# Performance work log

Measured on AMD Instinct MI355X. Metric: run time of the kernel, lower is better.

## Reference

```python
"""Hybrid streaming-encoder trunk: DEPTH pre-norm residual layers, each with a parallel-head-group token mixer
(forgetting attention heads + chunked spatial-gating MLP channel groups sharing one input projection and one
output projection) followed by a dense SwiGLU FFN, then a final RMSNorm.

Inputs:  x (BATCH, SEQ, D_MODEL) float32 plus per-layer parameters stacked along a leading DEPTH axis.
Output:  (BATCH, SEQ, D_MODEL) float32.
"""
import jax, jax.numpy as jnp
from jax import lax

D_MODEL = 1024
BATCH = 1
SEQ = 16384
DEPTH = 4

CHUNK = 64
Q_BLOCK = 128
SGU_CHUNK = 128
HEAD_DIM = 64
D_ATTN = D_MODEL // 2
N_ATTN_HEADS = D_ATTN // HEAD_DIM
D_SGU = D_MODEL // 2
SGU_GROUP_DIM = 64
N_SGU_GROUPS = D_SGU // SGU_GROUP_DIM
D_MIX = D_ATTN + D_SGU
D_IN = 3 * D_ATTN + N_ATTN_HEADS + 2 * D_SGU
D_FF = -(-8 * D_MODEL // (3 * 256)) * 256
EPS = 1e-6


def rms_norm(x, g):
    xf = x.astype(jnp.float32)
    y = xf * lax.rsqrt(jnp.mean(xf * xf, axis=-1, keepdims=True) + EPS)
    return (y * g.astype(jnp.float32)).astype(x.dtype)


def layer_norm(x, g, b):
    xf = x.astype(jnp.float32)
    mu = jnp.mean(xf, axis=-1, keepdims=True)
    xc = xf - mu
    y = xc * lax.rsqrt(jnp.mean(xc * xc, axis=-1, keepdims=True) + EPS)
    return (y * g.astype(jnp.float32) + b.astype(jnp.float32)).astype(x.dtype)


def forgetting_attention(q, k, v, log_f):
    """FoX attention. q,k,v: (B,S,H,Dh); log_f: (B,S,H) float32 log forget gates.
    logit[t,s] = q_t.k_s/sqrt(Dh) + c[t] - c[s], c = cumsum(log f), frame-causal (s <= t).
    Swept over 128-query blocks. Returns (B,S,H*Dh)."""
    B, S, H, Dh = q.shape
    nb = S // Q_BLOCK
    c_bhs = jnp.cumsum(log_f, axis=1).transpose(0, 2, 1)
    q_blocks = q.reshape(B, nb, Q_BLOCK, H, Dh).transpose(1, 0, 2, 3, 4)
    cq_blocks = c_bhs.reshape(B, H, nb, Q_BLOCK).transpose(2, 0, 1, 3)
    starts = jnp.arange(nb, dtype=jnp.int32) * Q_BLOCK
    key_pos = jnp.arange(S, dtype=jnp.int32)
    scale = Dh ** -0.5

    def one_block(args):
        qb, cqb, start = args
        s = jnp.einsum('bqhd,bkhd->bhqk', qb, k).astype(jnp.float32) * scale
        s = s + cqb[..., :, None] - c_bhs[..., None, :]
        q_pos = start + jnp.arange(Q_BLOCK, dtype=jnp.int32)
        causal = key_pos[None, :] <= q_pos[:, None]
        s = jnp.where(causal, s, -jnp.inf)
        p = jax.nn.softmax(s, axis=-1).astype(v.dtype)
        return jnp.einsum('bhqk,bkhd->bqhd', p, v)

    out = lax.map(one_block, (q_blocks, cq_blocks, starts))
    return out.transpose(1, 0, 2, 3, 4).reshape(B, S, H * Dh)


def spatial_gating(z, ln_g, ln_b, w_s, b_s):
    """gMLP spatial gating unit over 128-position chunks, chunk-causal mask.
    z: (B,S,2*D_SGU) after GELU; w_s: (G,128,128); b_s: (G,128). Returns (B,S,D_SGU)."""
    B, S, _ = z.shape
    zu, zv = jnp.split(z, 2, axis=-1)
    zv = layer_norm(zv, ln_g, ln_b)
    nc = S // SGU_CHUNK
    zv = zv.reshape(B, nc, SGU_CHUNK, N_SGU_GROUPS, SGU_GROUP_DIM)
    pos = jnp.arange(SGU_CHUNK, dtype=jnp.int32) // CHUNK
    mask = (pos[None, :] <= pos[:, None]).astype(w_s.dtype)
    w = w_s * mask[None]
    mixed = jnp.einsum('gij,bcjgd->bcigd', w, zv) + b_s.T[None, None, :, :, None]
    return zu * mixed.reshape(B, S, D_SGU)


def setup_inputs(seed: int = 0) -> dict:
    key = jax.random.key(seed)
    ks = jax.random.split(key, 14)
    f32 = jnp.float32
    nrm = lambda k, shape, s: jax.random.normal(k, shape, f32) * s
    head_bias = jnp.linspace(1.0, 5.0, N_ATTN_HEADS, dtype=f32)
    return {
        'x': jax.random.normal(ks[0], (BATCH, SEQ, D_MODEL), f32),
        'mix_norm_g': 1.0 + nrm(ks[1], (DEPTH, D_MODEL), 0.05),
        'w_in': nrm(ks[2], (DEPTH, D_MODEL, D_IN), D_MODEL ** -0.5),
        'b_f': head_bias[None, :] + nrm(ks[3], (DEPTH, N_ATTN_HEADS), 0.1),
        'sgu_ln_g': 1.0 + nrm(ks[4], (DEPTH, D_SGU), 0.05),
        'sgu_ln_b': nrm(ks[5], (DEPTH, D_SGU), 0.02),
        'w_s': nrm(ks[6], (DEPTH, N_SGU_GROUPS, SGU_CHUNK, SGU_CHUNK), 0.5 * SGU_CHUNK ** -0.5),
        'b_s': 1.0 + nrm(ks[7], (DEPTH, N_SGU_GROUPS, SGU_CHUNK), 0.1),
        'out_norm_g': 1.0 + nrm(ks[8], (DEPTH, D_MIX), 0.05),
        'w_out': nrm(ks[9], (DEPTH, D_MIX, D_MODEL), D_MIX ** -0.5),
        'ffn_norm_g': 1.0 + nrm(ks[10], (DEPTH, D_MODEL), 0.05),
        'w_gate_up': nrm(ks[11], (DEPTH, D_MODEL, 2 * D_FF), D_MODEL ** -0.5),
        'w_down': nrm(ks[12], (DEPTH, D_FF, D_MODEL), D_FF ** -0.5),
        'final_norm_g': 1.0 + nrm(ks[13], (D_MODEL,), 0.05),
    }


def reference(x, mix_norm_g, w_in, b_f, sgu_ln_g, sgu_ln_b, w_s, b_s, out_norm_g, w_out,
              ffn_norm_g, w_gate_up, w_down, final_norm_g):
    B, S, _ = x.shape
    for l in range(DEPTH):
        xn = rms_norm(x, mix_norm_g[l])
        h = xn @ w_in[l]
        q, k, v, f_logit, z = jnp.split(
            h, [D_ATTN, 2 * D_ATTN, 3 * D_ATTN, 3 * D_ATTN + N_ATTN_HEADS], axis=-1)
        q = q.reshape(B, S, N_ATTN_HEADS, HEAD_DIM)
        k = k.reshape(B, S, N_ATTN_HEADS, HEAD_DIM)
        v = v.reshape(B, S, N_ATTN_HEADS, HEAD_DIM)
        log_f = jax.nn.log_sigmoid(f_logit.astype(jnp.float32) + b_f[l].astype(jnp.float32))
        attn = forgetting_attention(q, k, v, log_f)
        sgu = spatial_gating(jax.nn.gelu(z, approximate=False),
                             sgu_ln_g[l], sgu_ln_b[l], w_s[l], b_s[l])
        merged = jnp.concatenate(
            [rms_norm(attn, out_norm_g[l, :D_ATTN]), rms_norm(sgu, out_norm_g[l, D_ATTN:])], axis=-1)
        x = x + merged @ w_out[l]
        xn = rms_norm(x, ffn_norm_g[l])
        gate, up = jnp.split(xn @ w_gate_up[l], 2, axis=-1)
        x = x + (jax.nn.silu(gate) * up) @ w_down[l]
    return rms_norm(x, final_norm_g)
```

## Files before the change

kernel.hip:

```cpp
#define MK_MULTI 0
#include <hip/hip_runtime.h>
#include <hip/hip_cooperative_groups.h>
#include <cstdio>
#include <cstdint>
namespace pg8 {
#define PG8_LAS __attribute__((address_space(3)))
typedef unsigned short bf16_t;
typedef short bf16x8 __attribute__((ext_vector_type(8)));
typedef float f32x4 __attribute__((ext_vector_type(4)));
typedef unsigned u32x4 __attribute__((ext_vector_type(4)));
constexpr int BM = 256, BK = 64, HALF = 128, HTB = HALF * BK * 2  , STAGE_BYTES = 8 * HTB, NXCD = 8, WGM = 8;

__host__ __device__ __forceinline__ int lds_byte(int r, int c) { const int st = (r >> 4) * 2 + (c >> 5), rr = r & 15, cc = c & 31, ob = rr * 64 + cc * 2; return st * 1024 + (ob ^ (((ob >> 9) & 1) << 5)); }
__host__ __device__ __forceinline__ void stage_rc(int b, int& R, int& C) { const int st = b / 1024, sb = b % 1024, swz = sb ^ (((sb >> 9) & 1) << 5); R = (st >> 1) * 16 + swz / 64; C = (st & 1) * 32 + (swz % 64) / 2; }
__host__ __device__ __forceinline__ int perm32(int rho) { const int n = rho >> 4, i = rho & 15; return 8 * (i >> 2) + 4 * n + (i & 3); }

struct Unit { int pm, pn; };
struct Gemm { const bf16_t* A; const bf16_t* Bt; int M, N, K; };

struct StaticOrder {
    int nM, nN, nwg, G, c;
    __host__ __device__ void init(int M, int N, int G_, int c_) { nM = M / BM; nN = N / BM; nwg = nM * nN; G = G_; c = c_; }
    __host__ __device__ bool next(int i, Unit& u) const {
        const long L = (long)i * G + c; if (L >= nwg) return false;
        int wgid = (int)L; { const int q = nwg / NXCD, r = nwg % NXCD, xcd = wgid % NXCD, off = wgid / NXCD; wgid = (xcd < r ? xcd * (q + 1) : r * (q + 1) + (xcd - r) * q) + off; }
        const int nig = WGM * nN, gid = wgid / nig, fm = gid * WGM, gsz = (nM - fm) < WGM ? (nM - fm) : WGM;
        u.pm = fm + ((wgid % nig) % gsz); u.pn = (wgid % nig) / gsz; return true;
    }
    __device__ __forceinline__ void a_ready(const Unit&) const {}
    __device__ __forceinline__ void done(const Unit&) const {}
};

__device__ __forceinline__ unsigned cvt_pk_bf16(float lo, float hi) { unsigned r; asm volatile("v_cvt_pk_bf16_f32 %0, %1, %2" : "=v"(r) : "v"(lo), "v"(hi)); return r; }
typedef float f32x2 __attribute__((ext_vector_type(2)));
__device__ __forceinline__ f32x2 gelu_pk(f32x2 v) {
    const f32x2 av = __builtin_elementwise_abs(v), d = av * 0.2316418882f + 1.0f;
    f32x2 t; t.x = __builtin_amdgcn_rcpf(d.x); t.y = __builtin_amdgcn_rcpf(d.y);
    f32x2 q = t * 0.5307027145f + (-0.7265760135f); q = q * t + 0.7107068705f; q = q * t + (-0.142248368f); q = q * t + 0.127414796f; q = q * t;
    const f32x2 s = (v * v) * (-0.72134752044f);
    f32x2 e; e.x = __builtin_amdgcn_exp2f(s.x); e.y = __builtin_amdgcn_exp2f(s.y);
    const f32x2 m = v * (q * e), r = v - m;
    f32x2 o; o.x = v.x < 0.f ? m.x : r.x; o.y = v.y < 0.f ? m.y : r.y; return o;
}
constexpr float C2Q = 0.125f * 1.4426950408889634f;
struct EpiInProj {
    static constexpr bool PERM = true, AFTER_DRAIN = false;
    bf16_t* O; size_t split_stride; const float* rstd; unsigned* kmax;
    __device__ __forceinline__ void operator()(const f32x4 (&acc)[2][2][4][2], const Unit& u, int wr, int wc, int fr, int fq) const {
        const int t = u.pn >> 1; float kmx[2] = {0.f, 0.f}; bf16_t* base = O + (size_t)t * split_stride;
        const int row0 = u.pm * BM + wr * 64 + fr, col0 = (u.pn & 1) * 256 + wc * 32 + 8 * fq;
        const float s0 = (t == 0) ? C2Q : 1.0f;
#pragma unroll
        for (int ai = 0; ai < 2; ++ai)
#pragma unroll
            for (int m = 0; m < 4; ++m) { const int row = row0 + ai * HALF + m * 16; const float rs = rstd[row] * s0; bf16_t* rowp = base + (size_t)row * 512 + col0;
#pragma unroll
                for (int bj = 0; bj < 2; ++bj) { f32x4 v0 = acc[ai][bj][m][0] * rs, v1 = acc[ai][bj][m][1] * rs;
                    if (t == 1) { const f32x4 q0 = v0 * v0, q1 = v1 * v1; float sq = ((q0[0] + q0[1]) + (q0[2] + q0[3])) + ((q1[0] + q1[1]) + (q1[2] + q1[3])); sq += __shfl_xor(sq, 16); sq += __shfl_xor(sq, 32); kmx[bj] = fmaxf(kmx[bj], sq); }
                    if (t >= 3) { f32x2 a = gelu_pk((f32x2){v0[0], v0[1]}), b = gelu_pk((f32x2){v0[2], v0[3]}), c = gelu_pk((f32x2){v1[0], v1[1]}), d = gelu_pk((f32x2){v1[2], v1[3]});
                        v0 = (f32x4){a.x, a.y, b.x, b.y}; v1 = (f32x4){c.x, c.y, d.x, d.y}; }
                    u32x4 w; w.x = cvt_pk_bf16(v0[0], v0[1]); w.y = cvt_pk_bf16(v0[2], v0[3]); w.z = cvt_pk_bf16(v1[0], v1[1]); w.w = cvt_pk_bf16(v1[2], v1[3]);
                    *(u32x4*)(rowp + bj * HALF) = w; } }
        if (t == 1) {
#pragma unroll
            for (int bj = 0; bj < 2; ++bj) { float v = kmx[bj]; v = fmaxf(v, __shfl_xor(v, 1)); v = fmaxf(v, __shfl_xor(v, 2)); v = fmaxf(v, __shfl_xor(v, 4)); v = fmaxf(v, __shfl_xor(v, 8));
                if (fr == 0 && fq == 0) atomicMax(kmax + ((u.pn & 1) * 4 + bj * 2 + (wc >> 1)) * 2 + (wc & 1), __float_as_uint(v)); } }
    }
};
struct EpiResid {
    static constexpr bool PERM = false, AFTER_DRAIN = false;
    const float* base; float* out;
    __device__ __forceinline__ void operator()(const f32x4 (&acc)[2][2][4][2], const Unit& u, int wr, int wc, int fr, int fq) const {
        const int col0 = u.pn * BM + wc * 32 + 4 * fq;
#pragma unroll
        for (int ai = 0; ai < 2; ++ai)
#pragma unroll
            for (int m = 0; m < 4; ++m) { const size_t off = (size_t)(u.pm * BM + ai * HALF + wr * 64 + m * 16 + fr) * 1024 + col0;
#pragma unroll
                for (int bj = 0; bj < 2; ++bj)
#pragma unroll
                    for (int n = 0; n < 2; ++n) { const f32x4 b = *(const f32x4*)(base + off + bj * HALF + n * 16); *(f32x4*)(out + off + bj * HALF + n * 16) = b + acc[ai][bj][m][n]; } }
    }
};
struct EpiSwiGLU {
    static constexpr bool PERM = true, AFTER_DRAIN = false;
    bf16_t* H; const float* rstd;
    __device__ __forceinline__ void operator()(const f32x4 (&acc)[2][2][4][2], const Unit& u, int wr, int wc, int fr, int fq) const {
        const int row0 = u.pm * BM + wr * 64 + fr, col0 = u.pn * 128 + wc * 32 + 8 * fq;
#pragma unroll
        for (int ai = 0; ai < 2; ++ai)
#pragma unroll
            for (int m = 0; m < 4; ++m) { const int row = row0 + ai * HALF + m * 16; const float rs = rstd[row];
                float hv[8];
#pragma unroll
                for (int n = 0; n < 2; ++n)
#pragma unroll
                    for (int e = 0; e < 4; ++e) { const float g = acc[ai][0][m][n][e] * rs, up = acc[ai][1][m][n][e] * rs;
                        const float sg = __builtin_amdgcn_rcpf(1.0f + __builtin_amdgcn_exp2f(-1.4426950408889634f * g)); hv[n * 4 + e] = g * sg * up; }
                u32x4 w; w.x = cvt_pk_bf16(hv[0], hv[1]); w.y = cvt_pk_bf16(hv[2], hv[3]); w.z = cvt_pk_bf16(hv[4], hv[5]); w.w = cvt_pk_bf16(hv[6], hv[7]);
                *(u32x4*)(H + (size_t)row * 2816 + col0) = w; }
    }
};
template <class Epi, class Sched, bool ALIGN_EPI = false, bool SP2 = false>
__device__ __forceinline__ void gemm_phase(PG8_LAS unsigned char* lds, const Gemm g, const Sched& S, const Epi& E) {
    int tid = threadIdx.x; asm volatile("" : "+v"(tid));
    const int wid = __builtin_amdgcn_readfirstlane(tid >> 6), lane = tid & 63, wr = wid >> 2, wc = wid & 3, fr = lane & 15, fq = lane >> 4;
    const int K = g.K, nt = K / BK;
    unsigned voffA[2], voffB[2];
#pragma unroll
    for (int i = 0; i < 2; ++i) { int R, C; stage_rc(tid * 16 + i * 8192, R, C); const int Rb = Epi::PERM ? ((R & ~31) + perm32(R & 31)) : R;
        voffA[i] = (unsigned)(R * K + C) * 2u; voffB[i] = (unsigned)(Rb * K + C) * 2u; }
    const size_t kstep = (size_t)(BK * 2);
    const size_t hstep = (size_t)HALF * K * 2;
    const size_t tstep = 2 * hstep;
    const unsigned ldsw = (unsigned)wid * 1024u;
    const int aoff = lds_byte(wr * 64 + fr, fq * 8), boff = lds_byte(wc * 32 + fr, fq * 8);
#define PG8_SA(b, h) (((b) * 2 + (h)) * HTB)
#define PG8_SB(b, h) ((4 + (b) * 2 + (h)) * HTB)
#define PG8_STAGE(bufoff, gbase, voff) do { _Pragma("unroll") for (int _i = 0; _i < 2; ++_i) \
        __builtin_amdgcn_global_load_lds((const unsigned*)((const char*)(gbase) + (voff)[_i]), (PG8_LAS unsigned*)(lds + (bufoff) + ldsw + _i * 8192), 16, 0, 0); } while (0)
#define PG8_LDA(dst, b, h) do { _Pragma("unroll") for (int m = 0; m < 4; ++m) _Pragma("unroll") for (int k = 0; k < 2; ++k) dst[m][k] = *(const PG8_LAS bf16x8*)(lds + PG8_SA(b, h) + aoff + m * 2048 + k * 1024); } while (0)
#define PG8_LDB(dst, b, h) do { _Pragma("unroll") for (int n = 0; n < 2; ++n) _Pragma("unroll") for (int k = 0; k < 2; ++k) dst[n][k] = *(const PG8_LAS bf16x8*)(lds + PG8_SB(b, h) + boff + n * 2048 + k * 1024); } while (0)
#define PG8_MMA(ai, bj, At, Bt) do { __builtin_amdgcn_s_setprio(1); _Pragma("unroll") for (int m = 0; m < 4; ++m) _Pragma("unroll") for (int n = 0; n < 2; ++n) _Pragma("unroll") for (int k = 0; k < 2; ++k) \
        acc[ai][bj][m][n] = __builtin_amdgcn_mfma_f32_16x16x32_bf16(Bt[n][k], At[m][k], acc[ai][bj][m][n], 0, 0, 0); __builtin_amdgcn_s_setprio(0); } while (0)
#define PG8_WAIT_V(n) asm volatile("s_waitcnt vmcnt(" #n ")" ::: "memory")
#define PG8_WAIT_L(n) asm volatile("s_waitcnt lgkmcnt(" #n ")" ::: "memory")
#define PG8_BAR __builtin_amdgcn_s_barrier()
#define PG8_SCHED __builtin_amdgcn_sched_barrier(0)
    Unit cur, nxt; int ui = 0;
    if (!S.next(0, cur)) return;
    f32x4 acc[2][2][4][2];
#pragma unroll
    for (int a = 0; a < 2; ++a)
#pragma unroll
        for (int b = 0; b < 2; ++b)
#pragma unroll
            for (int m = 0; m < 4; ++m)
#pragma unroll
                for (int n = 0; n < 2; ++n) acc[a][b][m][n] = (f32x4){0.f, 0.f, 0.f, 0.f};
    bf16x8 At[4][2], B0[2][2], B1[2][2];
    const char* cA = (const char*)g.A + (size_t)cur.pm * tstep; const char* cB = (const char*)g.Bt + (size_t)cur.pn * tstep;
    S.a_ready(cur);
    if constexpr (SP2) {
        PG8_STAGE(PG8_SB(0, 0), cB, voffB); PG8_STAGE(PG8_SB(0, 1), cB + hstep, voffB); PG8_STAGE(PG8_SA(0, 0), cA, voffA); PG8_STAGE(PG8_SA(0, 1), cA + hstep, voffA);
        if (wr == 1) PG8_BAR;
        PG8_WAIT_V(2); PG8_BAR;
        PG8_STAGE(PG8_SB(1, 0), cB + kstep, voffB); PG8_STAGE(PG8_SA(1, 0), cA + kstep, voffA); PG8_STAGE(PG8_SB(1, 1), cB + hstep + kstep, voffB);
        PG8_WAIT_V(6); PG8_BAR;
    } else {
        PG8_STAGE(PG8_SB(0, 0), cB, voffB); PG8_STAGE(PG8_SA(0, 0), cA, voffA); PG8_STAGE(PG8_SB(0, 1), cB + hstep, voffB); PG8_STAGE(PG8_SA(0, 1), cA + hstep, voffA);
        if (wr == 1) PG8_BAR;
        PG8_WAIT_V(4); PG8_BAR;
        PG8_STAGE(PG8_SB(1, 0), cB + kstep, voffB); PG8_STAGE(PG8_SA(1, 0), cA + kstep, voffA); PG8_STAGE(PG8_SB(1, 1), cB + hstep + kstep, voffB);
        PG8_WAIT_V(6); PG8_BAR;
    }
    for (;;) {
        const bool has_next = S.next(ui + 1, nxt);
        const char* nA = has_next ? (const char*)g.A + (size_t)nxt.pm * tstep : cA; const char* nB = has_next ? (const char*)g.Bt + (size_t)nxt.pn * tstep : cB;
        for (int t = 0; t < nt; t += 2) {
            const bool last = (t == nt - 2);
            const char* a1 = cA + (size_t)(t + 1) * kstep;
            const char* a2 = last ? nA : cA + (size_t)(t + 2) * kstep; const char* b2 = last ? nB : cB + (size_t)(t + 2) * kstep;
            const char* a3 = a2 + kstep; const char* b3 = b2 + kstep;
            if (last && has_next) S.a_ready(nxt);
            if constexpr (SP2) {
            PG8_LDB(B0, 0, 0); PG8_LDB(B1, 0, 1); PG8_SCHED; PG8_LDA(At, 0, 0); PG8_STAGE(PG8_SA(1, 1), a1 + hstep, voffA);
            PG8_WAIT_V(8); PG8_WAIT_L(0); PG8_BAR; PG8_MMA(0, 0, At, B0); PG8_MMA(0, 1, At, B1); PG8_BAR; PG8_SCHED;
            PG8_LDA(At, 0, 1); PG8_STAGE(PG8_SB(0, 0), b2, voffB); PG8_STAGE(PG8_SB(0, 1), b2 + hstep, voffB); PG8_STAGE(PG8_SA(0, 0), a2, voffA);
            PG8_WAIT_V(8); PG8_WAIT_L(0); PG8_BAR; PG8_MMA(1, 0, At, B0); PG8_MMA(1, 1, At, B1); PG8_BAR; PG8_SCHED;
            PG8_LDB(B0, 1, 0); PG8_LDB(B1, 1, 1); PG8_SCHED; PG8_LDA(At, 1, 0); PG8_STAGE(PG8_SA(0, 1), a2 + hstep, voffA);
            PG8_WAIT_V(8); PG8_WAIT_L(0); PG8_BAR; PG8_MMA(0, 0, At, B0); PG8_MMA(0, 1, At, B1); PG8_BAR; PG8_SCHED;
            PG8_LDA(At, 1, 1); PG8_STAGE(PG8_SB(1, 0), b3, voffB); PG8_STAGE(PG8_SB(1, 1), b3 + hstep, voffB); PG8_STAGE(PG8_SA(1, 0), a3, voffA);
            PG8_WAIT_V(8); PG8_WAIT_L(0); PG8_BAR; PG8_MMA(1, 0, At, B0); PG8_MMA(1, 1, At, B1); PG8_BAR; PG8_SCHED;
            } else {
            PG8_LDB(B0, 0, 0); PG8_SCHED; PG8_LDA(At, 0, 0); PG8_STAGE(PG8_SA(1, 1), a1 + hstep, voffA);
            PG8_WAIT_L(8); PG8_BAR; PG8_WAIT_L(0); PG8_MMA(0, 0, At, B0); PG8_BAR; PG8_SCHED;
            PG8_LDB(B1, 0, 1); PG8_STAGE(PG8_SB(0, 0), b2, voffB);
            PG8_BAR; PG8_WAIT_L(0); PG8_MMA(0, 1, At, B1); PG8_BAR;
            PG8_LDA(At, 0, 1); PG8_STAGE(PG8_SA(0, 0), a2, voffA);
            PG8_BAR; PG8_WAIT_L(0); PG8_MMA(1, 0, At, B0); PG8_BAR; PG8_SCHED;
            PG8_STAGE(PG8_SB(0, 1), b2 + hstep, voffB);
            PG8_WAIT_V(6); PG8_BAR; PG8_MMA(1, 1, At, B1); PG8_BAR;
            PG8_LDB(B0, 1, 0); PG8_SCHED; PG8_LDA(At, 1, 0); PG8_STAGE(PG8_SA(0, 1), a2 + hstep, voffA);
            PG8_WAIT_L(8); PG8_BAR; PG8_WAIT_L(0); PG8_MMA(0, 0, At, B0); PG8_BAR; PG8_SCHED;
            PG8_LDB(B1, 1, 1); PG8_STAGE(PG8_SB(1, 0), b3, voffB);
            PG8_BAR; PG8_WAIT_L(0); PG8_MMA(0, 1, At, B1); PG8_BAR;
            PG8_LDA(At, 1, 1); PG8_STAGE(PG8_SA(1, 0), a3, voffA);
            PG8_BAR; PG8_WAIT_L(0); PG8_MMA(1, 0, At, B0); PG8_BAR; PG8_SCHED;
            PG8_STAGE(PG8_SB(1, 1), b3 + hstep, voffB);
            PG8_WAIT_V(6); PG8_BAR; PG8_MMA(1, 1, At, B1); PG8_BAR;
            }
        }
        if constexpr (ALIGN_EPI) { if (wr == 0) PG8_BAR; }
        if constexpr (!Epi::AFTER_DRAIN) { E(acc, cur, wr, wc, fr, fq); S.done(cur); }
        if (!has_next) break;
#pragma unroll
        for (int a = 0; a < 2; ++a)
#pragma unroll
            for (int b = 0; b < 2; ++b)
#pragma unroll
                for (int m = 0; m < 4; ++m)
#pragma unroll
                    for (int n = 0; n < 2; ++n) acc[a][b][m][n] = (f32x4){0.f, 0.f, 0.f, 0.f};
        cur = nxt; cA = nA; cB = nB; ++ui;
        if constexpr (ALIGN_EPI) { if (wr == 1) PG8_BAR; }
    }
    PG8_WAIT_V(0);
    if constexpr (!ALIGN_EPI) { if (wr == 0) PG8_BAR; }
    PG8_BAR;
    if constexpr (Epi::AFTER_DRAIN) { E.fused(acc, cur, wr, wc, fr, fq, lds, wid, lane); S.done(cur); }
#undef PG8_SA
#undef PG8_SB
#undef PG8_STAGE
#undef PG8_LDA
#undef PG8_LDB
#undef PG8_MMA
#undef PG8_WAIT_V
#undef PG8_WAIT_L
#undef PG8_BAR
#undef PG8_SCHED
}
}
#include <hip/hip_bf16.h>
#include <cmath>
namespace attn_body {
using bf16=__hip_bfloat16;
using bf16x8=__attribute__((ext_vector_type(8)))short;
using s16x4=__attribute__((ext_vector_type(4)))short;
using f32x16=__attribute__((ext_vector_type(16)))float;
using u32x4=__attribute__((ext_vector_type(4)))unsigned;
constexpr int BATCH=1,NHEAD=8,SEQ=16384,D=64,DM=NHEAD*D;
constexpr int NW=8,QBLK=32,QB=QBLK*NW,KVBLK=64,NQB=SEQ/QB;
constexpr int ATTN_PITCH=DM, ATTN_UNIT_ROWS=QB;
__device__ __forceinline__ int crow(int r,int hi){return (r&3)+8*(r>>2)+4*hi;}
#define SBAR() __builtin_amdgcn_sched_barrier(0)
__device__ __forceinline__ void cmask(f32x16&p0,f32x16&p1,int jb,int qrel,int hi){
  const float NEG=-INFINITY; int kb=64*jb+4*hi;
  #pragma unroll
  for(int r=0;r<16;++r){int kv=kb+(r&3)+8*(r>>2); if(kv>qrel)p0[r]=NEG; if(kv+32>qrel)p1[r]=NEG;}
}

constexpr int NSLOT=3, SLOTB=8192;
constexpr int LDS_K=0, LDS_V=NSLOT*SLOTB, LDS_WS=2*NSLOT*SLOTB, LDS_OST=LDS_WS+NW*64*4, LDS_BYTES=LDS_OST+NW*4096;
constexpr float C2=0.125f*1.4426950408889634f;
__device__ __forceinline__ void glds16(const void*gsrc,unsigned lds_dst){unsigned keep;
  asm volatile("s_mov_b32 %0, m0\n\ts_mov_b32 m0, %2\n\ts_nop 0\n\tglobal_load_lds_dwordx4 %1, off\n\ts_mov_b32 m0, %0":"=&s"(keep):"v"(gsrc),"s"(lds_dst):"memory");}
__device__ __forceinline__ float max3f(float a,float b,float c){float r;asm("v_max3_f32 %0, %1, %2, %3":"=v"(r):"v"(a),"v"(b),"v"(c));return r;}
__device__ __forceinline__ float max2f(float a,float b){float r;asm("v_max_f32_e32 %0, %1, %2":"=v"(r):"v"(a),"v"(b));return r;}
__device__ __forceinline__ float fadd_s(float a,float b){float r;asm("v_add_f32_e32 %0, %1, %2":"=v"(r):"v"(a),"v"(b));return r;}
__device__ __forceinline__ float fsub_s(float a,float b){float r;asm("v_sub_f32_e32 %0, %1, %2":"=v"(r):"v"(a),"v"(b));return r;}
typedef float f32x2_t __attribute__((ext_vector_type(2))); typedef __bf16 bf16x2_t __attribute__((ext_vector_type(2)));
__device__ __forceinline__ unsigned cvtpk_s(float lo,float hi){f32x2_t v={lo,hi};bf16x2_t b=__builtin_convertvector(v,bf16x2_t);return __builtin_bit_cast(unsigned,b);}
#define WAIT_BAR(N) asm volatile("s_waitcnt vmcnt(" #N ") lgkmcnt(0)\n\ts_barrier":::"memory")

__device__ __forceinline__ void qkt(f32x16&p0,f32x16&p1,const char*Kslot,const bf16x8*qr,const f32x16&negm,int r32,int hi){
  const char*kb=Kslot+hi*1024+r32*16;
  #pragma unroll
  for(int d0=0;d0<4;++d0){
    const bf16x8 b0=*reinterpret_cast<const bf16x8*>(kb+d0*2048);
    const bf16x8 b1=*reinterpret_cast<const bf16x8*>(kb+d0*2048+512);
    if(d0==0){p0=__builtin_amdgcn_mfma_f32_32x32x16_bf16(b0,qr[0],negm,0,0,0);p1=__builtin_amdgcn_mfma_f32_32x32x16_bf16(b1,qr[0],negm,0,0,0);}
    else{p0=__builtin_amdgcn_mfma_f32_32x32x16_bf16(b0,qr[d0],p0,0,0,0);p1=__builtin_amdgcn_mfma_f32_32x32x16_bf16(b1,qr[d0],p1,0,0,0);}}
}
typedef __attribute__((address_space(3))) const char* lds_cptr;
typedef short v4i16_t __attribute__((ext_vector_type(4)));
__device__ __forceinline__ void kload8(bf16x8*kf,lds_cptr kp){
  kf[0]=*(const __attribute__((address_space(3))) bf16x8*)(kp);      kf[1]=*(const __attribute__((address_space(3))) bf16x8*)(kp+512);
  kf[2]=*(const __attribute__((address_space(3))) bf16x8*)(kp+2048); kf[3]=*(const __attribute__((address_space(3))) bf16x8*)(kp+2560);
  kf[4]=*(const __attribute__((address_space(3))) bf16x8*)(kp+4096); kf[5]=*(const __attribute__((address_space(3))) bf16x8*)(kp+4608);
  kf[6]=*(const __attribute__((address_space(3))) bf16x8*)(kp+6144); kf[7]=*(const __attribute__((address_space(3))) bf16x8*)(kp+6656);
}
__device__ __forceinline__ void kload2(bf16x8*kf,lds_cptr kp,int j){ kf[2*j]=*(const __attribute__((address_space(3))) bf16x8*)(kp+j*2048); kf[2*j+1]=*(const __attribute__((address_space(3))) bf16x8*)(kp+j*2048+512); }
__device__ __forceinline__ s16x4 vtr(lds_cptr p){ return __builtin_bit_cast(s16x4,__builtin_amdgcn_ds_read_tr16_b64_v4i16((__attribute__((address_space(3))) v4i16_t*)p)); }
__device__ __forceinline__ float rowmax(const f32x16&p0,const f32x16&p1){
  float a=max3f(p0[0],p0[1],p1[0]),b=max3f(p0[2],p0[3],p1[1]);a=max3f(a,p1[2],p1[3]);
  #pragma unroll
  for(int r=4;r<16;r+=4){a=max3f(a,p0[r],p0[r+1]);b=max3f(b,p0[r+2],p0[r+3]);a=max3f(a,p1[r],p1[r+1]);b=max3f(b,p1[r+2],p1[r+3]);}
  const float m=max2f(a,b);
  auto rr=__builtin_amdgcn_permlane32_swap(__float_as_uint(m),__float_as_uint(m),false,false);
  return max2f(__uint_as_float(rr[0]),__uint_as_float(rr[1]));
}
__device__ __forceinline__ void pv(f32x16*o,int vb,bf16x8 pa0,bf16x8 pa1,bf16x8 pa2,bf16x8 pa3){
  #pragma unroll
  for(int d0=0;d0<2;++d0){s16x4 lo[4],hi[4];
    #pragma unroll
    for(int ks=0;ks<4;++ks){
      asm volatile("ds_read_b64_tr_b16 %0,%1 offset:%c2":"=&v"(lo[ks]):"v"(vb),"i"(d0*4096+ks*1024):"memory");
      asm volatile("ds_read_b64_tr_b16 %0,%1 offset:%c2":"=&v"(hi[ks]):"v"(vb),"i"(d0*4096+ks*1024+512):"memory");}
    asm volatile("s_waitcnt lgkmcnt(0)":::"memory");SBAR();
    #define PK(k) (bf16x8){lo[k][0],lo[k][1],lo[k][2],lo[k][3],hi[k][0],hi[k][1],hi[k][2],hi[k][3]}
    o[d0]=__builtin_amdgcn_mfma_f32_32x32x16_bf16(pa0,PK(0),o[d0],0,0,0);
    o[d0]=__builtin_amdgcn_mfma_f32_32x32x16_bf16(pa1,PK(1),o[d0],0,0,0);
    o[d0]=__builtin_amdgcn_mfma_f32_32x32x16_bf16(pa2,PK(2),o[d0],0,0,0);
    o[d0]=__builtin_amdgcn_mfma_f32_32x32x16_bf16(pa3,PK(3),o[d0],0,0,0);
    #undef PK
  }
}
typedef float f32x4_t __attribute__((ext_vector_type(4)));

#ifndef ATTN_STORE16
#define ATTN_STORE16(p,v) (*(u32x4*)(p)=(v))
#endif
constexpr int FCH=64;
constexpr int F2_CK=LDS_BYTES, FOX2_LDS_BYTES=F2_CK+FCH*64*4;
template<int THRL> __device__ __forceinline__ void fox_unit2(int h,int qb,int jc,float kn,const bf16*Q,const bf16*__restrict__ K,const bf16*__restrict__ V,bf16*O,float*ML,const float*__restrict__ c2h,char*shm,float*qmx){
  int tid=threadIdx.x; asm volatile("":"+v"(tid)); const int lane=tid&63,r32=lane&31,hi=lane>>5; const int wid=__builtin_amdgcn_readfirstlane(tid>>6);
  const long rowbase=0; const int q0=qb*QB;
  const bf16*Qw=Q+(rowbase+q0+wid*QBLK)*DM+h*D;
  const bf16*Kh=K+rowbase*DM+h*D,*Vh=V+rowbase*DM+h*D;
  const unsigned lds0=(unsigned)(uintptr_t)shm;
  float*wsf=(float*)(shm+LDS_WS)+wid*64;
  float*ckl=(float*)(shm+F2_CK);
  const int NTg=(q0+QB)/KVBLK;
  bf16x8 qr[4];
  #pragma unroll
  for(int d0=0;d0<4;++d0)qr[d0]=*reinterpret_cast<const bf16x8*>(&Qw[(long)r32*DM+d0*16+hi*8]);
  int ts;
  { float qs=0.f;
    #pragma unroll
    for(int d0=0;d0<4;++d0)
      #pragma unroll
      for(int e=0;e<8;++e){ const float v=__builtin_bit_cast(float,(unsigned)(unsigned short)qr[d0][e]<<16); qs+=v*v; }
    { auto rr=__builtin_amdgcn_permlane32_swap(__float_as_uint(qs),__float_as_uint(qs),false,false); qs=__uint_as_float(rr[0])+__uint_as_float(rr[1]); }
    #pragma unroll
    for(int o_=1;o_<32;o_<<=1) qs=__builtin_fmaxf(qs,__shfl_xor(qs,o_));
    if(lane==0)qmx[wid]=qs;
    __syncthreads();
    float q2=qmx[0];
    #pragma unroll
    for(int w_=1;w_<8;++w_)q2=__builtin_fmaxf(q2,qmx[w_]);
    const float lim=c2h[q0]+152.0f+2.0f*sqrtf(q2)*kn;
    ts=__syncthreads_count((tid<NTg-4)&&(c2h[64*tid+63]>lim)); ts&=~3; }
  const int t1=NTg-FCH*jc; int t0=t1-FCH; t0=t0<0?0:t0; t0=t0<ts?ts:t0;
  if(t0>=t1){ if(hi==0){ float*mlp=ML+((long)(q0+wid*QBLK+r32)*NHEAD+h)*2; mlp[0]=-1.0e30f; mlp[1]=0.f; } return; }
  const int NT=t1-t0;
  const int NTm=(jc==0)?NT:(1<<20);
  { const float cref=c2h[q0]; const int nck=NT*64;
    for(int i=tid*4;i<nck;i+=2048){ f32x4_t v=*(const f32x4_t*)(c2h+t0*64+i); v=v-cref; *(f32x4_t*)(ckl+i)=v; } }
  asm volatile("s_waitcnt vmcnt(0)":::"memory");
  const bf16*ksrc=Kh+(long)(t0*KVBLK+lane)*DM+wid*8;
  const bf16*vsrc=Vh+(long)(t0*KVBLK+16*(wid&3)+(lane>>2))*DM+(wid>>2)*32+(lane&3)*8;
  const unsigned kdst=lds0+LDS_K+wid*1024, vdst=lds0+LDS_V+wid*1024;
  #define DMA_K(t,slot) glds16(ksrc+(long)(t)*KVBLK*DM,(unsigned)__builtin_amdgcn_readfirstlane(kdst+(slot)))
  #define DMA_V(t,slot) glds16(vsrc+(long)(t)*KVBLK*DM,(unsigned)__builtin_amdgcn_readfirstlane(vdst+(slot)))
  const int vb0=(int)(lds0+LDS_V)+((lane>>4)&1)*32+(lane&3)*8+(4*hi+((lane&15)>>2))*64;
  const char*Kbase=shm+LDS_K; bf16x8 kf[8];
  const lds_cptr shm3=(lds_cptr)shm; const lds_cptr kp0=shm3+LDS_K+hi*1024+r32*16; const lds_cptr vp0=shm3+LDS_V+((lane>>4)&1)*32+(lane&3)*8+(4*hi+((lane&15)>>2))*64;
  DMA_K(0,0);DMA_V(0,0);DMA_K(1,SLOTB);
  float mhat=0.f,l_reg=0.f;f32x16 o[2];o[0]=f32x16{};o[1]=f32x16{};f32x16 negm=f32x16{};asm volatile("":"+v"(negm));
  const int qrel=wid*QBLK+r32;
  #define CMASK(P0,P1,t) do{int jb_=(t)-(NTm-4); if(jb_>=0)cmask(P0,P1,jb_,qrel,hi);}while(0)
  #define BIAS(P0,P1,t) do{ const float*cb_=ckl+(t)*64+4*hi; _Pragma("unroll") for(int g_=0;g_<4;++g_){ const f32x4_t a_=*(const f32x4_t*)(cb_+8*g_), b_=*(const f32x4_t*)(cb_+32+8*g_); _Pragma("unroll") for(int e_=0;e_<4;++e_){P0[4*g_+e_]-=a_[e_];P1[4*g_+e_]-=b_[e_];} SBAR(); } }while(0)
  bool resc=false;
  #define START(P0,P1) do{ const float rm=rowmax(P0,P1); resc=false; \
    { const float dl=rm; mhat=fadd_s(mhat,dl); \
      _Pragma("unroll") for(int r=0;r<16;++r){P0[r]=fsub_s(P0[r],dl);P1[r]=fsub_s(P1[r],dl);} \
      _Pragma("unroll") for(int r=0;r<16;++r)negm[r]=-mhat; asm volatile("":"+v"(negm)); } \
    _Pragma("unroll") for(int r=0;r<16;++r)P0[r]=__builtin_amdgcn_exp2f(P0[r]); }while(0)
  #define RESC() do{ if(resc){ asm volatile("s_waitcnt lgkmcnt(0)":::"memory"); \
      _Pragma("unroll") for(int d_=0;d_<2;++d_) _Pragma("unroll") for(int r=0;r<16;++r)o[d_][r]*=wsf[crow(r,hi)]; } }while(0)
  f32x16 pA0,pA1,pB0,pB1;
  int sl_prev=0,sl_cur=0,sl_next=SLOTB;
  #define ROT() do{sl_prev=sl_cur;sl_cur=sl_next;sl_next=(sl_next==(NSLOT-1)*SLOTB)?0:sl_next+SLOTB;}while(0)
  DMA_K(2,2*SLOTB);
  WAIT_BAR(3);
  qkt(pA0,pA1,Kbase,qr,negm,r32,hi);asm volatile("s_nop 15\n\ts_nop 7":"+v"(pA0),"+v"(pA1));BIAS(pA0,pA1,0);CMASK(pA0,pA1,0);
  START(pA0,pA1);
  _Pragma("unroll") for(int r=0;r<16;++r)pA1[r]=__builtin_amdgcn_exp2f(pA1[r]);
  WAIT_BAR(0);
  DMA_K(3,0);DMA_V(1,SLOTB);
  ROT();
  kload8(kf,kp0+sl_cur);
  WAIT_BAR(2);
  s16x4 vlo[8],vhi[8]; u32x4 pw0,pw1,pw2,pw3;
  #define PKW(P,B) cvtpk_s(P[B],P[B+1])
  #define PAF(k) __builtin_bit_cast(bf16x8,pw##k)
  #define VFR(i) (bf16x8){vlo[i][0],vlo[i][1],vlo[i][2],vlo[i][3],vhi[i][0],vhi[i][1],vhi[i][2],vhi[i][3]}
  #define PIN(x) asm volatile("":"+v"(x))
  #define MX3(a,b,c) __builtin_fmaxf(__builtin_fmaxf((a),(b)),(c))
  #define GAPA(MF,A0,A1,A2,A3,W0,W1,PW) do{ MF; sacc+=A0; sacc+=A1; sacc+=A2; sacc+=A3; PIN(sacc); W0; W1; PIN(PW); SBAR(); }while(0)
  #define EX(v) __builtin_amdgcn_exp2f(v)
  #define GAPB(MF,X,B) do{ MF; X[B]=EX(X[B]); X[B+1]=EX(X[B+1]); X[B+2]=EX(X[B+2]); X[B+3]=EX(X[B+3]); PIN(X); SBAR(); }while(0)
  #define VRD(i) do{ vlo[i]=vtr(vp_+(((i)>>2)*4096+((i)&3)*1024)); vhi[i]=vtr(vp_+(((i)>>2)*4096+((i)&3)*1024+512)); }while(0)
  #define KRD(G,j) do{ if(G){ kload2(kf,kp0+sl_next,j); SBAR(); } }while(0)
  #define STEP(C0,C1,P0,P1,t,GK,GV,GL) do{ SBAR(); \
    const lds_cptr vp_=vp0+sl_prev; \
    VRD(0); SBAR(); float sacc=(P0[0]+P0[1]); \
    GAPA(C0=__builtin_amdgcn_mfma_f32_32x32x16_bf16(kf[0],qr[0],negm,0,0,0), P0[2],P0[3],P0[4],P0[5],     pw0[0]=PKW(P0,0), pw0[1]=PKW(P0,2), pw0); \
    VRD(4); SBAR(); GAPA(C1=__builtin_amdgcn_mfma_f32_32x32x16_bf16(kf[1],qr[0],negm,0,0,0), P0[6],P0[7],P0[8],P0[9],     pw0[2]=PKW(P0,4), pw0[3]=PKW(P0,6), pw0); \
    VRD(1); SBAR(); GAPA(C0=__builtin_amdgcn_mfma_f32_32x32x16_bf16(kf[2],qr[1],C0,0,0,0),   P0[10],P0[11],P0[12],P0[13], pw1[0]=PKW(P0,8), pw1[1]=PKW(P0,10), pw1); \
    VRD(5); SBAR(); GAPA(C1=__builtin_amdgcn_mfma_f32_32x32x16_bf16(kf[3],qr[1],C1,0,0,0),   P0[14],P0[15],P1[0],P1[1],   pw1[2]=PKW(P0,12),pw1[3]=PKW(P0,14), pw1); \
    VRD(2); SBAR(); GAPA(C0=__builtin_amdgcn_mfma_f32_32x32x16_bf16(kf[4],qr[2],C0,0,0,0),   P1[2],P1[3],P1[4],P1[5],     pw2[0]=PKW(P1,0), pw2[1]=PKW(P1,2), pw2); \
    VRD(6); SBAR(); GAPA(C1=__builtin_amdgcn_mfma_f32_32x32x16_bf16(kf[5],qr[2],C1,0,0,0),   P1[6],P1[7],P1[8],P1[9],     pw2[2]=PKW(P1,4), pw2[3]=PKW(P1,6), pw2); \
    VRD(3); SBAR(); GAPA(C0=__builtin_amdgcn_mfma_f32_32x32x16_bf16(kf[6],qr[3],C0,0,0,0),   P1[10],P1[11],P1[12],P1[13], pw3[0]=PKW(P1,8), pw3[1]=PKW(P1,10), pw3); \
    VRD(7); SBAR(); GAPA(C1=__builtin_amdgcn_mfma_f32_32x32x16_bf16(kf[7],qr[3],C1,0,0,0),   P1[14],P1[15],0.f,0.f,       pw3[2]=PKW(P1,12),pw3[3]=PKW(P1,14), pw3); \
    l_reg+=sacc; \
    if(GK){DMA_K((t)+3,sl_cur);} if(GV){DMA_V((t)+1,sl_next);} \
    BIAS(C0,C1,t); CMASK(C0,C1,t); \
    { float a=MX3(C0[0],C0[1],C1[0]),b=MX3(C0[2],C0[3],C1[1]); a=MX3(a,C1[2],C1[3]); \
      _Pragma("unroll") for(int r=4;r<16;r+=4){a=MX3(a,C0[r],C0[r+1]);b=MX3(b,C0[r+2],C0[r+3]);a=MX3(a,C1[r],C1[r+1]);b=MX3(b,C1[r+2],C1[r+3]);} \
      float rm=__builtin_fmaxf(a,b); { auto rr=__builtin_amdgcn_permlane32_swap(__float_as_uint(rm),__float_as_uint(rm),false,false); rm=__builtin_fmaxf(__uint_as_float(rr[0]),__uint_as_float(rr[1])); } \
      resc=false; \
      if(__builtin_expect(__any(rm>(float)THRL),0)){ const float dl=__builtin_fmaxf(rm,0.f); mhat+=dl; \
        _Pragma("unroll") for(int r=0;r<16;++r){C0[r]-=dl;C1[r]-=dl;} \
        _Pragma("unroll") for(int r=0;r<16;++r)negm[r]=-mhat; asm volatile("":"+v"(negm)); \
        const float f=__builtin_amdgcn_exp2f(-dl); l_reg*=f; if(hi==0)wsf[r32]=f; resc=true; } } \
    SBAR(); \
    GAPB(o[0]=__builtin_amdgcn_mfma_f32_32x32x16_bf16(PAF(0),VFR(0),o[0],0,0,0), C0,0); \
    GAPB(o[1]=__builtin_amdgcn_mfma_f32_32x32x16_bf16(PAF(0),VFR(4),o[1],0,0,0), C0,4); \
    KRD(GL,0); GAPB(o[0]=__builtin_amdgcn_mfma_f32_32x32x16_bf16(PAF(1),VFR(1),o[0],0,0,0), C0,8); \
    KRD(GL,1); GAPB(o[1]=__builtin_amdgcn_mfma_f32_32x32x16_bf16(PAF(1),VFR(5),o[1],0,0,0), C0,12); \
    KRD(GL,2); GAPB(o[0]=__builtin_amdgcn_mfma_f32_32x32x16_bf16(PAF(2),VFR(2),o[0],0,0,0), C1,0); \
    KRD(GL,3); GAPB(o[1]=__builtin_amdgcn_mfma_f32_32x32x16_bf16(PAF(2),VFR(6),o[1],0,0,0), C1,4); \
    GAPB(o[0]=__builtin_amdgcn_mfma_f32_32x32x16_bf16(PAF(3),VFR(3),o[0],0,0,0), C1,8); \
    GAPB(o[1]=__builtin_amdgcn_mfma_f32_32x32x16_bf16(PAF(3),VFR(7),o[1],0,0,0), C1,12); \
    }while(0)
  int t=1;
  #undef CMASK
  #define CMASK(P0,P1,t) do{}while(0)
  for(;t+5<NT;t+=2){
    STEP(pB0,pB1,pA0,pA1,t,true,true,true);     WAIT_BAR(2); RESC(); ROT();
    STEP(pA0,pA1,pB0,pB1,t+1,true,true,true);   WAIT_BAR(2); RESC(); ROT();
  }
  #undef CMASK
  #define CMASK(P0,P1,t) do{int jb_=(t)-(NTm-4); if(jb_>=0)cmask(P0,P1,jb_,qrel,hi);}while(0)
  #define ENDW(tt) do{ if((tt)+3<NT){WAIT_BAR(2);} else if((tt)+2<NT){WAIT_BAR(1);} else {WAIT_BAR(0);} }while(0)
  for(;t+1<NT;t+=2){
    STEP(pB0,pB1,pA0,pA1,t,(t+3<NT),(t+1<NT),(t+1<NT));       ENDW(t);   RESC(); ROT();
    STEP(pA0,pA1,pB0,pB1,t+1,(t+4<NT),(t+2<NT),(t+2<NT));     ENDW(t+1); RESC(); ROT();
  }
  STEP(pB0,pB1,pA0,pA1,NT-1,false,false,false); RESC();
  { float sacc=pB0[0]+pB0[1]; _Pragma("unroll") for(int r=2;r<16;++r)sacc+=pB0[r]; _Pragma("unroll") for(int r=0;r<16;++r)sacc+=pB1[r]; l_reg+=sacc;
    pw0=(u32x4){PKW(pB0,0),PKW(pB0,2),PKW(pB0,4),PKW(pB0,6)};pw1=(u32x4){PKW(pB0,8),PKW(pB0,10),PKW(pB0,12),PKW(pB0,14)};pw2=(u32x4){PKW(pB1,0),PKW(pB1,2),PKW(pB1,4),PKW(pB1,6)};pw3=(u32x4){PKW(pB1,8),PKW(pB1,10),PKW(pB1,12),PKW(pB1,14)};
    SBAR(); pv(o,vb0+sl_cur,PAF(0),PAF(1),PAF(2),PAF(3)); }
  #undef PKW
  #undef PAF
  #undef VFR
  #undef PIN
  #undef MX3
  #undef GAPA
  #undef GAPB
  #undef EX
  #undef VRD
  #undef KRD
  #undef STEP
  #undef ENDW
  {auto rr=__builtin_amdgcn_permlane32_swap(__float_as_uint(l_reg),__float_as_uint(l_reg),false,false);l_reg=__uint_as_float(rr[0])+__uint_as_float(rr[1]);}
  if(hi==0){ wsf[32+r32]=l_reg; float*mlp=ML+((long)(q0+wid*QBLK+r32)*NHEAD+h)*2; mlp[0]=mhat; mlp[1]=l_reg; } asm volatile("s_waitcnt lgkmcnt(0)":::"memory");
  float rli[16];
  #pragma unroll
  for(int r=0;r<16;++r)rli[r]=__builtin_amdgcn_rcpf(wsf[32+crow(r,hi)]);
  bf16*Ow=O+(rowbase+q0+wid*QBLK)*DM+h*D;
  { bf16*stg=(bf16*)(shm+LDS_OST)+wid*2048;
    #pragma unroll
    for(int r=0;r<16;++r){const int orow=crow(r,hi);
      #pragma unroll
      for(int d0=0;d0<2;++d0)stg[orow*64+d0*32+r32]=__float2bfloat16(o[d0][r]*rli[r]);}
    asm volatile("s_waitcnt lgkmcnt(0)":::"memory");
    #pragma unroll
    for(int i=0;i<4;++i){const int row=i*8+(lane>>3),ch=lane&7; const u32x4 v=*(const u32x4*)(stg+row*64+ch*8); ATTN_STORE16(Ow+(long)row*DM+ch*8,v);} }
  asm volatile("s_waitcnt lgkmcnt(0)\n\ts_barrier":::"memory");
  #undef DMA_K
  #undef DMA_V
  #undef CMASK
  #undef BIAS
  #undef START
  #undef RESC
  #undef ROT
}

#undef SBAR
#undef WAIT_BAR
}
namespace cg = cooperative_groups;
constexpr int S_ = 16384, DMOD = 1024, NL = 4, DIN = 2568, NIN = 2560, DFF = 2816, NGU = 5632, NHD = 8;
constexpr float EPSN = 1e-6f;
constexpr size_t MiB = 1u << 20;
constexpr size_t WS_CTL = 0, CTL_BYTES = 65536;
constexpr size_t WS_WF = 1 * MiB;
constexpr size_t WS_WIN = 2 * MiB;
constexpr size_t WS_WOUT = 22 * MiB;
constexpr size_t WS_WGU = 30 * MiB;
constexpr size_t WS_WD = 74 * MiB;
constexpr size_t WS_XB = 96 * MiB;
constexpr size_t WS_RSTD = 128 * MiB;
constexpr size_t WS_LOGF = 128 * MiB + 256 * 1024;
constexpr size_t WS_C2 = 129 * MiB;
constexpr size_t WS_QKVZ = 130 * MiB;
constexpr size_t WS_O = 210 * MiB;
constexpr size_t WS_MG = 226 * MiB;
constexpr size_t WS_H = 130 * MiB;
constexpr size_t WS_OP = 258 * MiB;
constexpr size_t WS_ML = 306 * MiB;
constexpr size_t WS_END = 310 * MiB;
static_assert(WS_H + (size_t)S_ * DFF * 2 <= WS_MG, "h overlay");
constexpr int LDS_BYTES = 147456;
constexpr int CW_KMAX = 8192, CW_BAR = 9216;
constexpr int NPHASE = 2 + 8 * NL;

#define LAS __attribute__((address_space(3)))
typedef unsigned short bf16r;
typedef unsigned v4u __attribute__((ext_vector_type(4)));
typedef float f32x4 __attribute__((ext_vector_type(4)));
typedef float f32x16 __attribute__((ext_vector_type(16)));
typedef short bf16x8 __attribute__((ext_vector_type(8)));
#define LDS_WAIT() asm volatile("s_waitcnt lgkmcnt(0)" ::: "memory")
__device__ __forceinline__ unsigned f2bf(float f) { unsigned u = __builtin_bit_cast(unsigned, f); return (u + 0x7fffu + ((u >> 16) & 1u)) >> 16; }
__device__ __forceinline__ unsigned pk2(float lo, float hi) { return f2bf(lo) | (f2bf(hi) << 16); }
__device__ __forceinline__ float bflo(unsigned w) { return __builtin_bit_cast(float, w << 16); }
__device__ __forceinline__ float bfhi(unsigned w) { return __builtin_bit_cast(float, w & 0xffff0000u); }
__device__ __forceinline__ float bf1(bf16r w) { return __builtin_bit_cast(float, (unsigned)w << 16); }
#define DPPF(v, ctrl) __builtin_bit_cast(float, __builtin_amdgcn_update_dpp(0, __builtin_bit_cast(int, (v)), (ctrl), 0xf, 0xf, true))
__device__ __forceinline__ float wave_sum(float v) {
    v += DPPF(v, 0xB1); v += DPPF(v, 0x4E); v += DPPF(v, 0x141); v += DPPF(v, 0x140);
    const int iv = __builtin_bit_cast(int, v);
    const float s0 = __builtin_bit_cast(float, __builtin_amdgcn_readlane(iv, 0)), s1 = __builtin_bit_cast(float, __builtin_amdgcn_readlane(iv, 16)),
                s2 = __builtin_bit_cast(float, __builtin_amdgcn_readlane(iv, 32)), s3 = __builtin_bit_cast(float, __builtin_amdgcn_readlane(iv, 48));
    return (s0 + s1) + (s2 + s3);
}
constexpr int PREP_P = 132;
__device__ __forceinline__ void prep_item(const float* W, int ldw, int srccol, const float* gs, bf16r* WT, int K, int dstrow, int k0, LAS float* scr, int lane) {
#pragma unroll 8
    for (int i = 0; i < 16; ++i) { const int kk = 2 * i + (lane >> 5); f32x4 w = *(const f32x4*)(W + (size_t)(k0 + kk) * ldw + srccol + 4 * (lane & 31)); if (gs) w = w * gs[k0 + kk];
        *(LAS f32x4*)(scr + kk * PREP_P + 4 * (lane & 31)) = w; }
    LDS_WAIT(); asm volatile("" ::: "memory");
    const int c = lane & 3;
#pragma unroll
    for (int j = 0; j < 8; ++j) { const int n = (lane >> 2) + 16 * j; const LAS float* s = scr + (8 * c) * PREP_P + n;
        v4u o; o.x = pk2(s[0 * PREP_P], s[1 * PREP_P]); o.y = pk2(s[2 * PREP_P], s[3 * PREP_P]); o.z = pk2(s[4 * PREP_P], s[5 * PREP_P]); o.w = pk2(s[6 * PREP_P], s[7 * PREP_P]);
        *(v4u*)(WT + (size_t)(dstrow + n) * K + k0 + 8 * c) = o; }
    LDS_WAIT(); asm volatile("" ::: "memory");
}
struct Ptrs {
    const float *x, *mixg, *w_in, *b_f, *lng, *lnb, *w_s, *b_s, *outg, *w_out, *ffng, *w_gu, *w_d, *fing;
    float* out; unsigned char* ws;
};
__device__ __forceinline__ void phase_prep(const Ptrs& P, LAS unsigned char* lds, int gw, int NGW, int wave, int lane) {
    LAS float* scr = (LAS float*)(lds + wave * (32 * PREP_P * 4));
    bf16r* WinT = (bf16r*)(P.ws + WS_WIN); bf16r* WoutT = (bf16r*)(P.ws + WS_WOUT); bf16r* WguT = (bf16r*)(P.ws + WS_WGU); bf16r* WdT = (bf16r*)(P.ws + WS_WD);
    constexpr int I_IN = 32 * 20, I_OUT = 32 * 8, I_GU = 32 * 44, I_D = 88 * 8, I_L = I_IN + I_OUT + I_GU + I_D;
    for (int it = gw; it < NL * I_L; it += NGW) {
        const int l = it / I_L; int r = it % I_L;
        if (r < I_IN) { const int kb = r / 20, nb = r % 20, n0 = 128 * nb, src = n0 < 1536 ? n0 : n0 + 8;
            prep_item(P.w_in + (size_t)l * DMOD * DIN, DIN, src, P.mixg + l * DMOD, WinT + (size_t)l * NIN * DMOD, DMOD, n0, 32 * kb, scr, lane); continue; }
        r -= I_IN;
        if (r < I_OUT) { const int kb = r / 8, nb = r % 8;
            prep_item(P.w_out + (size_t)l * DMOD * DMOD, DMOD, 128 * nb, P.outg + l * DMOD, WoutT + (size_t)l * DMOD * DMOD, DMOD, 128 * nb, 32 * kb, scr, lane); continue; }
        r -= I_OUT;
        if (r < I_GU) { const int kb = r / 44, nb = r % 44, n0 = 128 * nb, pn = n0 >> 8, src = (n0 & 255) == 0 ? 128 * pn : DFF + 128 * pn;
            prep_item(P.w_gu + (size_t)l * DMOD * NGU, NGU, src, P.ffng + l * DMOD, WguT + (size_t)l * NGU * DMOD, DMOD, n0, 32 * kb, scr, lane); continue; }
        r -= I_GU;
        { const int kb = r / 8, nb = r % 8;
            prep_item(P.w_d + (size_t)l * DFF * DMOD, DMOD, 128 * nb, nullptr, WdT + (size_t)l * DMOD * DFF, DFF, 128 * nb, 32 * kb, scr, lane); }
    }
    float* wf = (float*)(P.ws + WS_WF);
    for (int idx = gw * 64 + lane; idx < NL * 8 * DMOD; idx += NGW * 64) { const int l = idx >> 13, h = (idx >> 10) & 7, k = idx & 1023;
        wf[idx] = P.w_in[((size_t)l * DMOD + k) * DIN + 1536 + h] * P.mixg[l * DMOD + k]; }
}
template <int MODE>
__device__ __forceinline__ void phase_rowstats(const float* xin, bf16r* xb, float* rstd_out, const float* wf, const float* bfv, float* logf, const float* gfin, float* outp, int gw, int NGW, int lane) {
#pragma unroll 2
    for (int m = gw; m < S_; m += NGW) {
        const f32x4* xr = (const f32x4*)(xin + (size_t)m * DMOD) + lane;
        f32x4 v[4]; float s = 0.f;
#pragma unroll
        for (int j = 0; j < 4; ++j) { v[j] = xr[64 * j]; s += (v[j].x * v[j].x + v[j].y * v[j].y) + (v[j].z * v[j].z + v[j].w * v[j].w); }
        const float rs = 1.0f / sqrtf(wave_sum(s) * (1.0f / DMOD) + EPSN);
        if (MODE == 2) {
            f32x4* orow = (f32x4*)(outp + (size_t)m * DMOD) + lane; const f32x4* gr = (const f32x4*)gfin + lane;
#pragma unroll
            for (int j = 0; j < 4; ++j) orow[64 * j] = v[j] * rs * gr[64 * j];
        } else {
            unsigned long long* o8 = (unsigned long long*)(xb + (size_t)m * DMOD) + lane;
#pragma unroll
            for (int j = 0; j < 4; ++j) o8[64 * j] = (unsigned long long)pk2(v[j].x, v[j].y) | ((unsigned long long)pk2(v[j].z, v[j].w) << 32);
            if (lane == 0) rstd_out[m] = rs;
            if (MODE == 0) {
                float mine = 0.f;
#pragma unroll
                for (int h = 0; h < 8; ++h) { const f32x4* wr = (const f32x4*)(wf + h * DMOD) + lane; float d = 0.f;
#pragma unroll
                    for (int j = 0; j < 4; ++j) { const f32x4 w = wr[64 * j]; d += (v[j].x * w.x + v[j].y * w.y) + (v[j].z * w.z + v[j].w * w.w); }
                    d = wave_sum(d); if (lane == h) mine = d; }
                if (lane < 8) { const float z = mine * rs + bfv[lane]; logf[(size_t)lane * S_ + m] = fminf(z, 0.f) - log1pf(expf(-fabsf(z))); }
            }
        }
    }
}
__device__ __forceinline__ void cumsum_head(const float* logf, float* c2, int h, LAS unsigned char* lds, int tid) {
    LAS double* scr = (LAS double*)lds;
    const f32x4* src = (const f32x4*)(logf + (size_t)h * S_ + tid * 32);
    f32x4 v[8]; double sum = 0.0;
#pragma unroll
    for (int e = 0; e < 8; ++e) { v[e] = src[e]; sum += ((double)v[e].x + (double)v[e].y) + ((double)v[e].z + (double)v[e].w); }
    scr[tid] = sum; __syncthreads();
    double pre = 0.0; for (int i = 0; i < tid; ++i) pre += scr[i];
    f32x4* dst = (f32x4*)(c2 + (size_t)h * S_ + tid * 32);
#pragma unroll
    for (int e = 0; e < 8; ++e) { f32x4 o; pre += (double)v[e].x; o.x = (float)(pre * 1.4426950408889634); pre += (double)v[e].y; o.y = (float)(pre * 1.4426950408889634);
        pre += (double)v[e].z; o.z = (float)(pre * 1.4426950408889634); pre += (double)v[e].w; o.w = (float)(pre * 1.4426950408889634); dst[e] = o; }
    __syncthreads();
}
__device__ __forceinline__ void sgu_item(int c, const bf16r* ZU, const bf16r* ZV, bf16r* MG, const float* lng, const float* lnb, const float* wsl, const float* bsl,
                                         LAS unsigned char* lds, int wid, int lane) {
    LAS float* bsb = (LAS float*)lds;
    LAS bf16r* zt = (LAS bf16r*)(lds + 4096);
    const int r32 = lane & 31, hi = lane >> 5, g = wid, tid = wid * 64 + lane;
    bsb[tid] = bsl[tid]; bsb[tid + 512] = bsl[tid + 512];
    float gl[8], bl[8];
    { const f32x4 g0 = *(const f32x4*)(lng + 8 * lane), g1 = *(const f32x4*)(lng + 8 * lane + 4), b0 = *(const f32x4*)(lnb + 8 * lane), b1 = *(const f32x4*)(lnb + 8 * lane + 4);
      gl[0] = g0.x; gl[1] = g0.y; gl[2] = g0.z; gl[3] = g0.w; gl[4] = g1.x; gl[5] = g1.y; gl[6] = g1.z; gl[7] = g1.w;
      bl[0] = b0.x; bl[1] = b0.y; bl[2] = b0.z; bl[3] = b0.w; bl[4] = b1.x; bl[5] = b1.y; bl[6] = b1.z; bl[7] = b1.w; }
#pragma unroll 4
    for (int rr = 0; rr < 16; ++rr) { const int i = 16 * wid + rr; const size_t row = (size_t)c * 128 + i;
        const v4u zr = *(const v4u*)(ZV + row * 512 + 8 * lane);
        float z[8] = {bflo(zr.x), bfhi(zr.x), bflo(zr.y), bfhi(zr.y), bflo(zr.z), bfhi(zr.z), bflo(zr.w), bfhi(zr.w)};
        float s = 0.f;
#pragma unroll
        for (int e = 0; e < 8; ++e) s += z[e];
        const float mean = wave_sum(s) * (1.0f / 512.0f); float q = 0.f;
#pragma unroll
        for (int e = 0; e < 8; ++e) { z[e] -= mean; q += z[e] * z[e]; }
        const float rstd = 1.0f / sqrtf(wave_sum(q) * (1.0f / 512.0f) + EPSN);
#pragma unroll
        for (int e = 0; e < 8; ++e) z[e] = z[e] * rstd * gl[e] + bl[e];
        v4u zw; zw.x = pk2(z[0], z[1]); zw.y = pk2(z[2], z[3]); zw.z = pk2(z[4], z[5]); zw.w = pk2(z[6], z[7]);
        *(LAS v4u*)(zt + i * 512 + 8 * lane) = zw;
    }
    LDS_WAIT(); __syncthreads();
#pragma unroll 1
    for (int ni = 0; ni < 2; ++ni) {
        const int d = 64 * g + 32 * ni + r32;
        bf16x8 bfr[8];
#pragma unroll
        for (int ks = 0; ks < 8; ++ks) { const LAS bf16r* zp = zt + (16 * ks + 8 * hi) * 512 + d;
            v4u w; w.x = (unsigned)zp[0] | ((unsigned)zp[512] << 16); w.y = (unsigned)zp[1024] | ((unsigned)zp[1536] << 16); w.z = (unsigned)zp[2048] | ((unsigned)zp[2560] << 16); w.w = (unsigned)zp[3072] | ((unsigned)zp[3584] << 16);
            bfr[ks] = __builtin_bit_cast(bf16x8, w); }
        LDS_WAIT(); asm volatile("" ::: "memory");
        f32x16 acc[4];
#pragma unroll
        for (int mi = 0; mi < 4; ++mi) { acc[mi] = f32x16{};
#pragma unroll
            for (int ks = 0; ks < 8; ++ks) { if (mi < 2 && ks >= 4) continue;
                const float* wp = wsl + ((size_t)g * 128 + 32 * mi + r32) * 128 + 16 * ks + 8 * hi; const f32x4 a0 = *(const f32x4*)wp, a1 = *(const f32x4*)(wp + 4);
                v4u w; w.x = pk2(a0.x, a0.y); w.y = pk2(a0.z, a0.w); w.z = pk2(a1.x, a1.y); w.w = pk2(a1.z, a1.w);
                acc[mi] = __builtin_amdgcn_mfma_f32_32x32x16_bf16(__builtin_bit_cast(bf16x8, w), bfr[ks], acc[mi], 0, 0, 0); }
            asm volatile("" ::: "memory"); }
#pragma unroll
        for (int mi = 0; mi < 4; ++mi)
#pragma unroll
            for (int r = 0; r < 16; ++r) { const int i = 32 * mi + (r & 3) + 8 * (r >> 2) + 4 * hi;
                zt[i * 512 + d] = (bf16r)f2bf(acc[mi][r] + bsb[g * 128 + i]); }
        LDS_WAIT(); asm volatile("" ::: "memory");
    }
    __syncthreads();
#pragma unroll 4
    for (int rr = 0; rr < 16; ++rr) { const int i = 16 * wid + rr; const size_t row = (size_t)c * 128 + i;
        const v4u tr = *(const LAS v4u*)(zt + i * 512 + 8 * lane);
        const v4u ur = *(const v4u*)(ZU + row * 512 + 8 * lane);
        float a[8] = {bflo(tr.x) * bflo(ur.x), bfhi(tr.x) * bfhi(ur.x), bflo(tr.y) * bflo(ur.y), bfhi(tr.y) * bfhi(ur.y), bflo(tr.z) * bflo(ur.z), bfhi(tr.z) * bfhi(ur.z), bflo(tr.w) * bflo(ur.w), bfhi(tr.w) * bfhi(ur.w)};
        float ss = 0.f;
#pragma unroll
        for (int e = 0; e < 8; ++e) ss += a[e] * a[e];
        const float ra = 1.0f / sqrtf(wave_sum(ss) * (1.0f / 512.0f) + EPSN);
        v4u w; w.x = pk2(a[0] * ra, a[1] * ra); w.y = pk2(a[2] * ra, a[3] * ra); w.z = pk2(a[4] * ra, a[5] * ra); w.w = pk2(a[6] * ra, a[7] * ra);
        *(v4u*)(MG + row * 1024 + 512 + 8 * lane) = w;
    }
    LDS_WAIT(); __syncthreads();
}
__device__ __forceinline__ void combine_item(int c, const bf16r* O, const bf16r* OP1, const float* ML, bf16r* MG, int wid, int lane) {
#pragma unroll 4
    for (int rr = 0; rr < 16; ++rr) { const size_t row = (size_t)c * 128 + 16 * wid + rr;
        float a[8];
        { const int nch = ((int)(row >> 12)) + 1, hh = lane >> 3; float Mj[4], lj[4]; v4u oj[4];
#pragma unroll
          for (int j = 0; j < 4; ++j) { if (j < nch) { const float* mlp = ML + (size_t)j * S_ * 16 + (row * 8 + hh) * 2; Mj[j] = mlp[0]; lj[j] = mlp[1];
                  oj[j] = *(const v4u*)((j == 0 ? O : OP1 + (size_t)(j - 1) * S_ * 512) + row * 512 + 8 * lane); } else { Mj[j] = -1.0e30f; lj[j] = 0.f; oj[j] = (v4u){0u, 0u, 0u, 0u}; } }
          const float Mmax = fmaxf(fmaxf(Mj[0], Mj[1]), fmaxf(Mj[2], Mj[3])); float wsum = 0.f;
#pragma unroll
          for (int e = 0; e < 8; ++e) a[e] = 0.f;
#pragma unroll
          for (int j = 0; j < 4; ++j) { const float w = lj[j] > 0.f ? lj[j] * __builtin_amdgcn_exp2f(Mj[j] - Mmax) : 0.f; wsum += w;
              if (w > 0.f) { a[0] += w * bflo(oj[j].x); a[1] += w * bfhi(oj[j].x); a[2] += w * bflo(oj[j].y); a[3] += w * bfhi(oj[j].y); a[4] += w * bflo(oj[j].z); a[5] += w * bfhi(oj[j].z); a[6] += w * bflo(oj[j].w); a[7] += w * bfhi(oj[j].w); } }
          const float iw = 1.0f / wsum;
#pragma unroll
          for (int e = 0; e < 8; ++e) a[e] *= iw; }
        float ss = 0.f;
#pragma unroll
        for (int e = 0; e < 8; ++e) ss += a[e] * a[e];
        const float ra = 1.0f / sqrtf(wave_sum(ss) * (1.0f / 512.0f) + EPSN);
        v4u w; w.x = pk2(a[0] * ra, a[1] * ra); w.y = pk2(a[2] * ra, a[3] * ra); w.z = pk2(a[4] * ra, a[5] * ra); w.w = pk2(a[6] * ra, a[7] * ra);
        *(v4u*)(MG + row * 1024 + 8 * lane) = w;
    }
}
#define XB_TMO      128
#define XB_XCNT(j)  (256  + 64 * (j))
#define XB_XSUB(j)  (1280 + 64 * (j))
#define XB_XGEN(j)  (2304 + 64 * (j))
#define XB_TOP      3328
#define XB_TOPGEN   3392
#define XCD_BAR_WORDS 3456
#define XB_SPIN_CAP (1u << 18)

__device__ __forceinline__ unsigned xb_ld(unsigned* p)              { return __hip_atomic_load(p, __ATOMIC_RELAXED, __HIP_MEMORY_SCOPE_AGENT); }
__device__ __forceinline__ unsigned xb_add(unsigned* p, unsigned v) { return __hip_atomic_fetch_add(p, v, __ATOMIC_RELAXED, __HIP_MEMORY_SCOPE_AGENT); }
__device__ __forceinline__ unsigned xb_xcc_id() { return (unsigned)__builtin_amdgcn_s_getreg((3 << 11) | 20) & 0xFu; }
#define XB_SPIN(cond, bar) do { unsigned _sp = 0; while (cond) { __builtin_amdgcn_s_sleep(1); \
    if ((++_sp & 255u) == 0u) { if (xb_ld(&(bar)[XB_TMO])) break; if (_sp > XB_SPIN_CAP) { atomicAdd(&(bar)[XB_TMO], 1u); break; } } } } while (0)

struct XcdBarrier {
    unsigned* bar; unsigned x;
    volatile LAS unsigned* st;
};

__device__ __forceinline__ XcdBarrier xcd_barrier_post(unsigned* bar, volatile LAS unsigned* st) {
    XcdBarrier b; b.bar = bar; b.x = xb_xcc_id(); b.st = st;
    if (threadIdx.x == 0) (void)xb_add(&bar[XB_XCNT(b.x)], 1u);
    return b;
}
__device__ __forceinline__ void xcd_barrier_complete(unsigned* bar, unsigned x, unsigned& nloc, unsigned& nx) {
    const unsigned G = gridDim.x * gridDim.y * gridDim.z;
    unsigned sum, cnt, mine, sp = 0u;
    for (;;) {
        sum = 0u; cnt = 0u; mine = 0u;
#pragma unroll
        for (unsigned j = 0; j < 16; ++j) { const unsigned c = xb_ld(&bar[XB_XCNT(j)]); sum += c; cnt += (c > 0u) ? 1u : 0u; mine = (j == x) ? c : mine; }
        if (sum == G) break;
        __builtin_amdgcn_s_sleep(1);
        if ((++sp & 255u) == 0u) { if (xb_ld(&bar[XB_TMO])) break; if (sp > XB_SPIN_CAP) { atomicAdd(&bar[XB_TMO], 1u); break; } }
    }
    nloc = mine > 0u ? mine : 1u; nx = cnt > 0u ? cnt : 1u;
}

__device__ __forceinline__ void xcd_barrier(const XcdBarrier& b) {
    asm volatile("s_waitcnt vmcnt(0)" ::: "memory");
    __syncthreads();
    if (threadIdx.x == 0) {
        unsigned* bar = b.bar;
        __builtin_amdgcn_s_waitcnt(0);
        unsigned nloc = b.st[0], nx = b.st[1];
        if (nloc == 0u) { xcd_barrier_complete(bar, b.x, nloc, nx); b.st[0] = nloc; b.st[1] = nx; }
        const unsigned old = xb_add(&bar[XB_XSUB(b.x)], 1u);
        const unsigned gen = old / nloc;
        if (old + 1u == (gen + 1u) * nloc) {
            __builtin_amdgcn_fence(__ATOMIC_RELEASE, "agent");
            asm volatile("s_waitcnt vmcnt(0)" ::: "memory");
            const unsigned og = xb_add(&bar[XB_TOP], 1u);
            const unsigned tg = og / nx;
            if (og + 1u == (tg + 1u) * nx) xb_add(&bar[XB_TOPGEN], 1u);
            else XB_SPIN(xb_ld(&bar[XB_TOPGEN]) == tg, bar);
            __builtin_amdgcn_fence(__ATOMIC_ACQUIRE, "agent");
            xb_add(&bar[XB_XGEN(b.x)], 1u);
            asm volatile("s_waitcnt vmcnt(0)" ::: "memory");
        } else {
            XB_SPIN(xb_ld(&bar[XB_XGEN(b.x)]) == gen, bar);
            __builtin_amdgcn_fence(__ATOMIC_ACQUIRE, "agent");
            asm volatile("s_waitcnt vmcnt(0)" ::: "memory");
        }
    }
    __syncthreads();
}
#ifndef MK_MULTI
#define MK_MULTI 0
#endif
struct Args { const float* in[14]; float* out; unsigned char* ws; int ph_lo, ph_hi; };
__global__ void __launch_bounds__(512, 2) fox_fwd(Args args) {
    extern __shared__ __attribute__((aligned(16))) unsigned char lds[];
    cg::grid_group grid = cg::this_grid();
    LAS unsigned char* L = (LAS unsigned char*)lds;
    const int G = gridDim.x, bx = blockIdx.x;
    const int vcu = (G % 8 == 0) ? (bx % 8) * (G / 8) + bx / 8 : bx;
    const int NGW = G * 8;
#define IDS() int tid = threadIdx.x; asm volatile("" : "+v"(tid)); const int lane = tid & 63, wave = __builtin_amdgcn_readfirstlane(tid >> 6), gw = vcu * 8 + wave; (void)lane; (void)gw
    Ptrs P;
    P.x = args.in[0]; P.mixg = args.in[1]; P.w_in = args.in[2]; P.b_f = args.in[3]; P.lng = args.in[4]; P.lnb = args.in[5]; P.w_s = args.in[6]; P.b_s = args.in[7];
    P.outg = args.in[8]; P.w_out = args.in[9]; P.ffng = args.in[10]; P.w_gu = args.in[11]; P.w_d = args.in[12]; P.fing = args.in[13]; P.out = args.out; P.ws = args.ws;
    unsigned char* ws = args.ws;
    unsigned* ctl = (unsigned*)(ws + WS_CTL);
    float* wf = (float*)(ws + WS_WF);
    bf16r* WinT = (bf16r*)(ws + WS_WIN); bf16r* WoutT = (bf16r*)(ws + WS_WOUT); bf16r* WguT = (bf16r*)(ws + WS_WGU); bf16r* WdT = (bf16r*)(ws + WS_WD);
    bf16r* XB = (bf16r*)(ws + WS_XB); float* RSTD = (float*)(ws + WS_RSTD); float* LOGF = (float*)(ws + WS_LOGF); float* C2A = (float*)(ws + WS_C2);
    bf16r* QKVZ = (bf16r*)(ws + WS_QKVZ); bf16r* OB = (bf16r*)(ws + WS_O); bf16r* MG = (bf16r*)(ws + WS_MG); bf16r* HB = (bf16r*)(ws + WS_H); bf16r* OP1 = (bf16r*)(ws + WS_OP); float* MLB = (float*)(ws + WS_ML);
    constexpr size_t QS = (size_t)S_ * 512;
    const int lo = args.ph_lo, hi = args.ph_hi;
    { LAS unsigned* misc = (LAS unsigned*)(L + 147456 - 8); if (threadIdx.x < 2) misc[threadIdx.x] = 0u; __syncthreads(); }
    XcdBarrier xbar = xcd_barrier_post(ctl + CW_BAR, (volatile LAS unsigned*)(L + 147456 - 8));
    int ph = 0;
#define RUN() (ph >= lo && ph < hi)
#ifdef PROBE_SYNC
#define SEAM() do { ++ph; if (ph > lo && ph < hi) { if (ph == 1) { grid.sync(); grid.sync(); } else { xcd_barrier(xbar); xcd_barrier(xbar); } } } while (0)
#else
#define SEAM() do { ++ph; if (ph > lo && ph < hi) { if (ph == 1) grid.sync(); else xcd_barrier(xbar); } } while (0)
#endif
#ifdef PROBE_SMALL
#define REPS 2
#else
#define REPS 1
#endif
#ifdef PROBE_ATTN
#define REPA 2
#else
#define REPA 1
#endif

#ifndef NO_P0
    if (RUN()) { IDS(); for (int rp = 0; rp < REPS; ++rp) phase_prep(P, L, gw, NGW, wave, lane); }
#endif
    SEAM();
#ifndef NO_P0
    if (RUN()) { IDS(); for (int rp = 0; rp < REPS; ++rp) phase_rowstats<0>(P.x, XB, RSTD, wf, P.b_f, LOGF, nullptr, nullptr, gw, NGW, lane); }
#endif
    SEAM();
    for (int l = 0; l < NL; ++l) {
#ifndef NO_INPROJ
        if (RUN()) {
            if (bx >= G - NHD) { IDS(); for (int rp = 0; rp < REPS; ++rp) cumsum_head(LOGF, C2A, bx - (G - NHD), L, tid); }
            pg8::Gemm g{XB, WinT + (size_t)l * NIN * DMOD, S_, NIN, DMOD}; pg8::StaticOrder So; So.init(S_, NIN, G, bx);
            pg8::EpiInProj E{QKVZ, QS, RSTD, ctl + CW_KMAX + l * 16};
            pg8::gemm_phase<pg8::EpiInProj, pg8::StaticOrder, true, true>(L, g, So, E);
        }
#endif
        SEAM();
#ifndef NO_ATTN
        if (RUN()) {
            IDS(); LAS unsigned* bc = (LAS unsigned*)(L + 147456 - 64);
            for (int rp = 0; rp < REPA; ++rp)
            for (int qi = 0; qi < NHD; ++qi) { const int h = (bx + qi) & 7;
                const float kn = sqrtf((__uint_as_float(ctl[CW_KMAX + l * 16 + 2 * h]) + __uint_as_float(ctl[CW_KMAX + l * 16 + 2 * h + 1])) * 1.02f);
                for (;;) {
                    if (tid == 0) bc[0] = atomicAdd(ctl + ((rp * NL + l) * NHD + h) * 64, 1u);
                    __syncthreads(); const unsigned u = bc[0]; __syncthreads();
                    if (u >= 160u) break;
                    int qb, jc;
                    if (u < 64u) { qb = 63 - (int)(u >> 2); jc = (int)(u & 3u); } else if (u < 112u) { const int v = (int)u - 64; qb = 47 - v / 3; jc = v % 3; }
                    else if (u < 144u) { const int v = (int)u - 112; qb = 31 - (v >> 1); jc = v & 1; } else { qb = 15 - ((int)u - 144); jc = 0; }
                    attn_body::fox_unit2<8>(h, qb, jc, kn, (const attn_body::bf16*)QKVZ, (const attn_body::bf16*)(QKVZ + QS), (const attn_body::bf16*)(QKVZ + 2 * QS),
                                            (attn_body::bf16*)(jc == 0 ? OB : OP1 + (size_t)(jc - 1) * QS), MLB + (size_t)jc * S_ * 16, C2A + (size_t)h * S_, (char*)lds, (float*)(lds + 147456 - 48));
                } }
        }
#endif
        SEAM();
#ifndef NO_MERGE
        if (RUN()) {
            IDS(); for (int rp = 0; rp < REPS; ++rp) for (int it = vcu; it < 2 * (S_ / 128); it += G) {
                if (it < S_ / 128) sgu_item(it, QKVZ + 3 * QS, QKVZ + 4 * QS, MG, P.lng + l * 512, P.lnb + l * 512, P.w_s + (size_t)l * 8 * 128 * 128, P.b_s + l * 8 * 128, L, wave, lane);
                else combine_item(it - S_ / 128, OB, OP1, MLB, MG, wave, lane); }
        }
#endif
        SEAM();
#ifndef NO_OUTPROJ
        if (RUN()) {
            pg8::Gemm g{MG, WoutT + (size_t)l * DMOD * DMOD, S_, DMOD, DMOD}; pg8::StaticOrder So; So.init(S_, DMOD, G, bx);
            pg8::EpiResid E{l == 0 ? P.x : P.out, P.out};
            pg8::gemm_phase<pg8::EpiResid, pg8::StaticOrder, true, true>(L, g, So, E);
        }
#endif
        SEAM();
#ifndef NO_RS1
        if (RUN()) { IDS(); for (int rp = 0; rp < REPS; ++rp) phase_rowstats<1>(P.out, XB, RSTD, nullptr, nullptr, nullptr, nullptr, nullptr, gw, NGW, lane); }
#endif
        SEAM();
#ifndef NO_GU
        if (RUN()) {
            pg8::Gemm g{XB, WguT + (size_t)l * NGU * DMOD, S_, NGU, DMOD}; pg8::StaticOrder So; So.init(S_, NGU, G, bx);
            pg8::EpiSwiGLU E{HB, RSTD};
            pg8::gemm_phase<pg8::EpiSwiGLU, pg8::StaticOrder, true, true>(L, g, So, E);
        }
#endif
        SEAM();
#ifndef NO_DOWN
        if (RUN()) {
            pg8::Gemm g{HB, WdT + (size_t)l * DMOD * DFF, S_, DMOD, DFF}; pg8::StaticOrder So; So.init(S_, DMOD, G, bx);
            pg8::EpiResid E{P.out, P.out};
            pg8::gemm_phase<pg8::EpiResid, pg8::StaticOrder, true, true>(L, g, So, E);
        }
#endif
        SEAM();
#ifndef NO_RSN
        if (RUN()) { IDS();
            if (l + 1 < NL) for (int rp = 0; rp < REPS; ++rp) phase_rowstats<0>(P.out, XB, RSTD, wf + (size_t)(l + 1) * 8 * DMOD, P.b_f + (l + 1) * 8, LOGF, nullptr, nullptr, gw, NGW, lane);
            else phase_rowstats<2>(P.out, nullptr, nullptr, nullptr, nullptr, nullptr, P.fing, P.out, gw, NGW, lane);
        }
#endif
        SEAM();
    }
#undef RUN
#undef SEAM
}

extern "C" void kernel_launch(void* const* d_in, const int* in_sizes, int n_in, void* d_out, int out_size, void* d_ws, size_t ws_size, hipStream_t stream) {
    static int grid = 0;
    if (grid == 0) {
        if (n_in != 14 || out_size != S_ * DMOD || ws_size < WS_END) { fprintf(stderr, "kernel_launch: unexpected shapes (n_in %d out %d ws %zu)\n", n_in, out_size, ws_size); grid = -1; return; }
        int dev = 0, cus = 0, per_cu = 0;
        hipGetDevice(&dev); hipDeviceGetAttribute(&cus, hipDeviceAttributeMultiprocessorCount, dev);
        if (hipFuncSetAttribute((const void*)fox_fwd, hipFuncAttributeMaxDynamicSharedMemorySize, LDS_BYTES) != hipSuccess) { fprintf(stderr, "kernel_launch: hipFuncSetAttribute failed\n"); grid = -1; return; }
        if (hipOccupancyMaxActiveBlocksPerMultiprocessor(&per_cu, (const void*)fox_fwd, 512, LDS_BYTES) != hipSuccess || per_cu < 1) { fprintf(stderr, "kernel_launch: occupancy query says %d\n", per_cu); per_cu = 1; }
        (void)hipGetLastError();
        grid = cus * per_cu;
        fprintf(stderr, "kernel_launch: grid %d (cus %d x %d)\n", grid, cus, per_cu);
    }
    if (grid < 0) return;
    hipMemsetAsync((char*)d_ws + WS_CTL, 0, CTL_BYTES, stream);
    Args a{};
    for (int i = 0; i < 14; ++i) a.in[i] = (const float*)d_in[i];
    a.out = (float*)d_out; a.ws = (unsigned char*)d_ws;
#if MK_MULTI
    for (int p = 0; p < NPHASE; ++p) { a.ph_lo = p; a.ph_hi = p + 1; hipLaunchKernelGGL(fox_fwd, dim3(grid), dim3(512), LDS_BYTES, stream, a); }
#else
    a.ph_lo = 0; a.ph_hi = NPHASE;
    void* kargs[] = {&a};
    hipError_t e = hipLaunchCooperativeKernel((const void*)fox_fwd, dim3(grid), dim3(512), kargs, LDS_BYTES, stream);
    if (e != hipSuccess) fprintf(stderr, "kernel_launch: cooperative launch failed: %s (grid %d)\n", hipGetErrorString(e), grid);
#endif
}
```

Baseline: 3.307 ms.

## Fuse row statistics and forget-gate projection into GEMM epilogues, drop separate rowstats phases

Residual GEMM epilogues now write the bf16 copy of x and accumulate per-row sum of squares through fixed-point 64-bit atomics. Later epilogues compute rstd from those sums, which removes the standalone rowstats passes. The forget-gate logits become extra hi/lo bf16 columns of the in-projection GEMM, handled by a dedicated epilogue branch, and cumsum moves to its own phase. SGU work is pulled dynamically inside the attention phase, and next-layer weight prep overlaps with the gate-up GEMM on half the grid. Pointers are reloaded from kernel arguments to ease register pressure. In exchange the code adds atomic traffic, a larger in-projection N, and a hard requirement for a grid of at least 256.

```diff
diff --git a/kernel.hip b/kernel.hip
--- a/kernel.hip
+++ b/kernel.hip
@@ -43,17 +43,30 @@
     f32x2 o; o.x = v.x < 0.f ? m.x : r.x; o.y = v.y < 0.f ? m.y : r.y; return o;
 }
 constexpr float C2Q = 0.125f * 1.4426950408889634f;
+constexpr float RSS_INV = 1.0f / (1024.0f * 16777216.0f);
 struct EpiInProj {
     static constexpr bool PERM = true, AFTER_DRAIN = false;
-    bf16_t* O; size_t split_stride; const float* rstd; unsigned* kmax;
+    bf16_t* O; size_t split_stride; const unsigned long long* rss; unsigned* kmax; const float* bfv; float* logf;
     __device__ __forceinline__ void operator()(const f32x4 (&acc)[2][2][4][2], const Unit& u, int wr, int wc, int fr, int fq) const {
+        if (u.pn == 10) {
+            if (wc == 0 && fq == 0) {
+#pragma unroll
+                for (int ai = 0; ai < 2; ++ai)
+#pragma unroll
+                    for (int m = 0; m < 4; ++m) { const int row = u.pm * BM + wr * 64 + fr + ai * HALF + m * 16; const float rs = __builtin_amdgcn_rsqf((float)rss[row] * RSS_INV + 1e-6f);
+#pragma unroll
+                        for (int n = 0; n < 2; ++n)
+#pragma unroll
+                            for (int e = 0; e < 4; ++e) { const float z = (acc[ai][0][m][n][e] + acc[ai][1][m][n][e]) * rs + bfv[4 * n + e];
+                                logf[(size_t)(4 * n + e) * 16384 + row] = fminf(z, 0.f) - 0.6931471805599453f * __builtin_amdgcn_logf(1.0f + __builtin_amdgcn_exp2f(-1.4426950408889634f * fabsf(z))); } } }
+            return; }
         const int t = u.pn >> 1; float kmx[2] = {0.f, 0.f}; bf16_t* base = O + (size_t)t * split_stride;
         const int row0 = u.pm * BM + wr * 64 + fr, col0 = (u.pn & 1) * 256 + wc * 32 + 8 * fq;
         const float s0 = (t == 0) ? C2Q : 1.0f;
 #pragma unroll
         for (int ai = 0; ai < 2; ++ai)
 #pragma unroll
-            for (int m = 0; m < 4; ++m) { const int row = row0 + ai * HALF + m * 16; const float rs = rstd[row] * s0; bf16_t* rowp = base + (size_t)row * 512 + col0;
+            for (int m = 0; m < 4; ++m) { const int row = row0 + ai * HALF + m * 16; const float rs = __builtin_amdgcn_rsqf((float)rss[row] * RSS_INV + 1e-6f) * s0; bf16_t* rowp = base + (size_t)row * 512 + col0;
 #pragma unroll
                 for (int bj = 0; bj < 2; ++bj) { f32x4 v0 = acc[ai][bj][m][0] * rs, v1 = acc[ai][bj][m][1] * rs;
                     if (t == 1) { const f32x4 q0 = v0 * v0, q1 = v1 * v1; float sq = ((q0[0] + q0[1]) + (q0[2] + q0[3])) + ((q1[0] + q1[1]) + (q1[2] + q1[3])); sq += __shfl_xor(sq, 16); sq += __shfl_xor(sq, 32); kmx[bj] = fmaxf(kmx[bj], sq); }
@@ -69,28 +82,39 @@
 };
 struct EpiResid {
     static constexpr bool PERM = false, AFTER_DRAIN = false;
-    const float* base; float* out;
+    const float* base; float* out; bf16_t* xb; unsigned long long* rss;
     __device__ __forceinline__ void operator()(const f32x4 (&acc)[2][2][4][2], const Unit& u, int wr, int wc, int fr, int fq) const {
+        typedef unsigned u32x2v __attribute__((ext_vector_type(2)));
         const int col0 = u.pn * BM + wc * 32 + 4 * fq;
 #pragma unroll
         for (int ai = 0; ai < 2; ++ai)
 #pragma unroll
-            for (int m = 0; m < 4; ++m) { const size_t off = (size_t)(u.pm * BM + ai * HALF + wr * 64 + m * 16 + fr) * 1024 + col0;
+            for (int m = 0; m < 4; ++m) { const int row = u.pm * BM + ai * HALF + wr * 64 + m * 16 + fr; const size_t off = (size_t)row * 1024 + col0; float sq = 0.f;
 #pragma unroll
                 for (int bj = 0; bj < 2; ++bj)
 #pragma unroll
-                    for (int n = 0; n < 2; ++n) { const f32x4 b = *(const f32x4*)(base + off + bj * HALF + n * 16); *(f32x4*)(out + off + bj * HALF + n * 16) = b + acc[ai][bj][m][n]; } }
+                    for (int n = 0; n < 2; ++n) { const f32x4 b = *(const f32x4*)(base + off + bj * HALF + n * 16); const f32x4 o = b + acc[ai][bj][m][n]; *(f32x4*)(out + off + bj * HALF + n * 16) = o;
+                        u32x2v w; w.x = cvt_pk_bf16(o[0], o[1]); w.y = cvt_pk_bf16(o[2], o[3]); *(u32x2v*)(xb + off + bj * HALF + n * 16) = w;
+                        sq += (o[0] * o[0] + o[1] * o[1]) + (o[2] * o[2] + o[3] * o[3]); }
+                sq += __shfl_xor(sq, 16); sq += __shfl_xor(sq, 32);
+                if (fq == 0) { const unsigned long long qv = (unsigned long long)__float2ull_rn(sq * 16777216.0f);
+#ifdef PROBE_ATOM
+                    atomicAdd(rss + row, qv >> 1); atomicAdd(rss + row, qv - (qv >> 1));
+#else
+                    atomicAdd(rss + row, qv);
+#endif
+                } }
     }
 };
 struct EpiSwiGLU {
     static constexpr bool PERM = true, AFTER_DRAIN = false;
-    bf16_t* H; const float* rstd;
+    bf16_t* H; const unsigned long long* rss;
     __device__ __forceinline__ void operator()(const f32x4 (&acc)[2][2][4][2], const Unit& u, int wr, int wc, int fr, int fq) const {
         const int row0 = u.pm * BM + wr * 64 + fr, col0 = u.pn * 128 + wc * 32 + 8 * fq;
 #pragma unroll
         for (int ai = 0; ai < 2; ++ai)
 #pragma unroll
-            for (int m = 0; m < 4; ++m) { const int row = row0 + ai * HALF + m * 16; const float rs = rstd[row];
+            for (int m = 0; m < 4; ++m) { const int row = row0 + ai * HALF + m * 16; const float rs = __builtin_amdgcn_rsqf((float)rss[row] * RSS_INV + 1e-6f);
                 float hv[8];
 #pragma unroll
                 for (int n = 0; n < 2; ++n)
@@ -473,30 +497,30 @@
 #undef WAIT_BAR
 }
 namespace cg = cooperative_groups;
-constexpr int S_ = 16384, DMOD = 1024, NL = 4, DIN = 2568, NIN = 2560, DFF = 2816, NGU = 5632, NHD = 8;
+constexpr int S_ = 16384, DMOD = 1024, NL = 4, DIN = 2568, NIN = 2816, DFF = 2816, NGU = 5632, NHD = 8;
 constexpr float EPSN = 1e-6f;
 constexpr size_t MiB = 1u << 20;
 constexpr size_t WS_CTL = 0, CTL_BYTES = 65536;
-constexpr size_t WS_WF = 1 * MiB;
 constexpr size_t WS_WIN = 2 * MiB;
-constexpr size_t WS_WOUT = 22 * MiB;
-constexpr size_t WS_WGU = 30 * MiB;
-constexpr size_t WS_WD = 74 * MiB;
-constexpr size_t WS_XB = 96 * MiB;
-constexpr size_t WS_RSTD = 128 * MiB;
-constexpr size_t WS_LOGF = 128 * MiB + 256 * 1024;
-constexpr size_t WS_C2 = 129 * MiB;
-constexpr size_t WS_QKVZ = 130 * MiB;
-constexpr size_t WS_O = 210 * MiB;
-constexpr size_t WS_MG = 226 * MiB;
-constexpr size_t WS_H = 130 * MiB;
-constexpr size_t WS_OP = 258 * MiB;
-constexpr size_t WS_ML = 306 * MiB;
-constexpr size_t WS_END = 310 * MiB;
+constexpr size_t WS_WOUT = 24 * MiB;
+constexpr size_t WS_WGU = 32 * MiB;
+constexpr size_t WS_WD = 76 * MiB;
+constexpr size_t WS_XB = 98 * MiB;
+constexpr size_t WS_RSSM = 130 * MiB;
+constexpr size_t WS_RSSF = 130 * MiB + 128 * 1024;
+constexpr size_t WS_LOGF = 130 * MiB + 256 * 1024;
+constexpr size_t WS_C2 = 131 * MiB;
+constexpr size_t WS_QKVZ = 132 * MiB;
+constexpr size_t WS_O = 212 * MiB;
+constexpr size_t WS_MG = 228 * MiB;
+constexpr size_t WS_H = 132 * MiB;
+constexpr size_t WS_OP = 260 * MiB;
+constexpr size_t WS_ML = 308 * MiB;
+constexpr size_t WS_END = 312 * MiB;
 static_assert(WS_H + (size_t)S_ * DFF * 2 <= WS_MG, "h overlay");
 constexpr int LDS_BYTES = 147456;
-constexpr int CW_KMAX = 8192, CW_BAR = 9216;
-constexpr int NPHASE = 2 + 8 * NL;
+constexpr int CW_KMAX = 8192, CW_BAR = 9216, CW_SGUQ = 13312;
+constexpr int NPHASE = 3 + 7 * NL;
 
 #define LAS __attribute__((address_space(3)))
 typedef unsigned short bf16r;
@@ -531,15 +555,20 @@
         *(v4u*)(WT + (size_t)(dstrow + n) * K + k0 + 8 * c) = o; }
     LDS_WAIT(); asm volatile("" ::: "memory");
 }
+template <int OFF> __device__ __forceinline__ unsigned long long ldk() {
+    unsigned long long v; auto ka = __builtin_amdgcn_kernarg_segment_ptr();
+    asm volatile("s_load_dwordx2 %0, %1, %2\n\ts_waitcnt lgkmcnt(0)" : "=s"(v) : "s"(ka), "i"(OFF) : "memory");
+    return v;
+}
 struct Ptrs {
     const float *x, *mixg, *w_in, *b_f, *lng, *lnb, *w_s, *b_s, *outg, *w_out, *ffng, *w_gu, *w_d, *fing;
     float* out; unsigned char* ws;
 };
-__device__ __forceinline__ void phase_prep(const Ptrs& P, LAS unsigned char* lds, int gw, int NGW, int wave, int lane) {
+__device__ __forceinline__ void phase_prep(const Ptrs& P, LAS unsigned char* lds, int l0, int l1, int gw, int NGW, int wave, int lane) {
     LAS float* scr = (LAS float*)(lds + wave * (32 * PREP_P * 4));
     bf16r* WinT = (bf16r*)(P.ws + WS_WIN); bf16r* WoutT = (bf16r*)(P.ws + WS_WOUT); bf16r* WguT = (bf16r*)(P.ws + WS_WGU); bf16r* WdT = (bf16r*)(P.ws + WS_WD);
     constexpr int I_IN = 32 * 20, I_OUT = 32 * 8, I_GU = 32 * 44, I_D = 88 * 8, I_L = I_IN + I_OUT + I_GU + I_D;
-    for (int it = gw; it < NL * I_L; it += NGW) {
+    for (int it = l0 * I_L + gw; it < l1 * I_L; it += NGW) {
         const int l = it / I_L; int r = it % I_L;
         if (r < I_IN) { const int kb = r / 20, nb = r % 20, n0 = 128 * nb, src = n0 < 1536 ? n0 : n0 + 8;
             prep_item(P.w_in + (size_t)l * DMOD * DIN, DIN, src, P.mixg + l * DMOD, WinT + (size_t)l * NIN * DMOD, DMOD, n0, 32 * kb, scr, lane); continue; }
@@ -553,20 +582,22 @@
         { const int kb = r / 8, nb = r % 8;
             prep_item(P.w_d + (size_t)l * DFF * DMOD, DMOD, 128 * nb, nullptr, WdT + (size_t)l * DMOD * DFF, DFF, 128 * nb, 32 * kb, scr, lane); }
     }
-    float* wf = (float*)(P.ws + WS_WF);
-    for (int idx = gw * 64 + lane; idx < NL * 8 * DMOD; idx += NGW * 64) { const int l = idx >> 13, h = (idx >> 10) & 7, k = idx & 1023;
-        wf[idx] = P.w_in[((size_t)l * DMOD + k) * DIN + 1536 + h] * P.mixg[l * DMOD + k]; }
+    for (int idx = l0 * 262144 + gw * 64 + lane; idx < l1 * 262144; idx += NGW * 64) { const int l = idx >> 18, rr = (idx >> 10) & 255, k = idx & 1023; unsigned v = 0u;
+        if ((rr & 127) < 8) { const float w = P.w_in[((size_t)l * DMOD + k) * DIN + 1536 + (rr & 7)] * P.mixg[l * DMOD + k]; const unsigned hb = f2bf(w);
+            v = rr < 128 ? hb : f2bf(w - __builtin_bit_cast(float, hb << 16)); }
+        WinT[((size_t)l * NIN + 2560 + rr) * DMOD + k] = (bf16r)v; }
 }
 template <int MODE>
-__device__ __forceinline__ void phase_rowstats(const float* xin, bf16r* xb, float* rstd_out, const float* wf, const float* bfv, float* logf, const float* gfin, float* outp, int gw, int NGW, int lane) {
+__device__ __forceinline__ void phase_rowstats(const float* xin, bf16r* xb, unsigned long long* rss_out, const float* gfin, float* outp, int gw, int NGW, int lane) {
 #pragma unroll 2
     for (int m = gw; m < S_; m += NGW) {
         const f32x4* xr = (const f32x4*)(xin + (size_t)m * DMOD) + lane;
         f32x4 v[4]; float s = 0.f;
 #pragma unroll
         for (int j = 0; j < 4; ++j) { v[j] = xr[64 * j]; s += (v[j].x * v[j].x + v[j].y * v[j].y) + (v[j].z * v[j].z + v[j].w * v[j].w); }
-        const float rs = 1.0f / sqrtf(wave_sum(s) * (1.0f / DMOD) + EPSN);
+        const float tot = wave_sum(s);
         if (MODE == 2) {
+            const float rs = 1.0f / sqrtf(tot * (1.0f / DMOD) + EPSN);
             f32x4* orow = (f32x4*)(outp + (size_t)m * DMOD) + lane; const f32x4* gr = (const f32x4*)gfin + lane;
 #pragma unroll
             for (int j = 0; j < 4; ++j) orow[64 * j] = v[j] * rs * gr[64 * j];
@@ -574,16 +605,7 @@
             unsigned long long* o8 = (unsigned long long*)(xb + (size_t)m * DMOD) + lane;
 #pragma unroll
             for (int j = 0; j < 4; ++j) o8[64 * j] = (unsigned long long)pk2(v[j].x, v[j].y) | ((unsigned long long)pk2(v[j].z, v[j].w) << 32);
-            if (lane == 0) rstd_out[m] = rs;
-            if (MODE == 0) {
-                float mine = 0.f;
-#pragma unroll
-                for (int h = 0; h < 8; ++h) { const f32x4* wr = (const f32x4*)(wf + h * DMOD) + lane; float d = 0.f;
-#pragma unroll
-                    for (int j = 0; j < 4; ++j) { const f32x4 w = wr[64 * j]; d += (v[j].x * w.x + v[j].y * w.y) + (v[j].z * w.z + v[j].w * w.w); }
-                    d = wave_sum(d); if (lane == h) mine = d; }
-                if (lane < 8) { const float z = mine * rs + bfv[lane]; logf[(size_t)lane * S_ + m] = fminf(z, 0.f) - log1pf(expf(-fabsf(z))); }
-            }
+            if (lane == 0) rss_out[m] = (unsigned long long)__float2ull_rn(tot * 16777216.0f);
         }
     }
 }
@@ -611,7 +633,7 @@
     { const f32x4 g0 = *(const f32x4*)(lng + 8 * lane), g1 = *(const f32x4*)(lng + 8 * lane + 4), b0 = *(const f32x4*)(lnb + 8 * lane), b1 = *(const f32x4*)(lnb + 8 * lane + 4);
       gl[0] = g0.x; gl[1] = g0.y; gl[2] = g0.z; gl[3] = g0.w; gl[4] = g1.x; gl[5] = g1.y; gl[6] = g1.z; gl[7] = g1.w;
       bl[0] = b0.x; bl[1] = b0.y; bl[2] = b0.z; bl[3] = b0.w; bl[4] = b1.x; bl[5] = b1.y; bl[6] = b1.z; bl[7] = b1.w; }
-#pragma unroll 4
+#pragma unroll 2
     for (int rr = 0; rr < 16; ++rr) { const int i = 16 * wid + rr; const size_t row = (size_t)c * 128 + i;
         const v4u zr = *(const v4u*)(ZV + row * 512 + 8 * lane);
         float z[8] = {bflo(zr.x), bfhi(zr.x), bflo(zr.y), bfhi(zr.y), bflo(zr.z), bfhi(zr.z), bflo(zr.w), bfhi(zr.w)};
@@ -670,7 +692,7 @@
 }
 __device__ __forceinline__ void combine_item(int c, const bf16r* O, const bf16r* OP1, const float* ML, bf16r* MG, int wid, int lane) {
 #pragma unroll 4
-    for (int rr = 0; rr < 16; ++rr) { const size_t row = (size_t)c * 128 + 16 * wid + rr;
+    for (int rr = 0; rr < 8; ++rr) { const size_t row = (size_t)c * 64 + 8 * wid + rr;
         float a[8];
         { const int nch = ((int)(row >> 12)) + 1, hh = lane >> 3; float Mj[4], lj[4]; v4u oj[4];
 #pragma unroll
@@ -772,19 +794,31 @@
     const int vcu = (G % 8 == 0) ? (bx % 8) * (G / 8) + bx / 8 : bx;
     const int NGW = G * 8;
 #define IDS() int tid = threadIdx.x; asm volatile("" : "+v"(tid)); const int lane = tid & 63, wave = __builtin_amdgcn_readfirstlane(tid >> 6), gw = vcu * 8 + wave; (void)lane; (void)gw
-    Ptrs P;
-    P.x = args.in[0]; P.mixg = args.in[1]; P.w_in = args.in[2]; P.b_f = args.in[3]; P.lng = args.in[4]; P.lnb = args.in[5]; P.w_s = args.in[6]; P.b_s = args.in[7];
-    P.outg = args.in[8]; P.w_out = args.in[9]; P.ffng = args.in[10]; P.w_gu = args.in[11]; P.w_d = args.in[12]; P.fing = args.in[13]; P.out = args.out; P.ws = args.ws;
-    unsigned char* ws = args.ws;
-    unsigned* ctl = (unsigned*)(ws + WS_CTL);
-    float* wf = (float*)(ws + WS_WF);
-    bf16r* WinT = (bf16r*)(ws + WS_WIN); bf16r* WoutT = (bf16r*)(ws + WS_WOUT); bf16r* WguT = (bf16r*)(ws + WS_WGU); bf16r* WdT = (bf16r*)(ws + WS_WD);
-    bf16r* XB = (bf16r*)(ws + WS_XB); float* RSTD = (float*)(ws + WS_RSTD); float* LOGF = (float*)(ws + WS_LOGF); float* C2A = (float*)(ws + WS_C2);
-    bf16r* QKVZ = (bf16r*)(ws + WS_QKVZ); bf16r* OB = (bf16r*)(ws + WS_O); bf16r* MG = (bf16r*)(ws + WS_MG); bf16r* HB = (bf16r*)(ws + WS_H); bf16r* OP1 = (bf16r*)(ws + WS_OP); float* MLB = (float*)(ws + WS_ML);
+#define KIN(k) ((const float*)ldk<8 * (k)>())
+#define WSB() ((unsigned char*)ldk<120>())
+#define P_OUT ((float*)ldk<112>())
+#define ctl ((unsigned*)(WSB() + WS_CTL))
+#define WinT ((bf16r*)(WSB() + WS_WIN))
+#define WoutT ((bf16r*)(WSB() + WS_WOUT))
+#define WguT ((bf16r*)(WSB() + WS_WGU))
+#define WdT ((bf16r*)(WSB() + WS_WD))
+#define XB ((bf16r*)(WSB() + WS_XB))
+#define RSSM ((unsigned long long*)(WSB() + WS_RSSM))
+#define RSSF ((unsigned long long*)(WSB() + WS_RSSF))
+#define LOGF ((float*)(WSB() + WS_LOGF))
+#define C2A ((float*)(WSB() + WS_C2))
+#define QKVZ ((bf16r*)(WSB() + WS_QKVZ))
+#define OB ((bf16r*)(WSB() + WS_O))
+#define MG ((bf16r*)(WSB() + WS_MG))
+#define HB ((bf16r*)(WSB() + WS_H))
+#define OP1 ((bf16r*)(WSB() + WS_OP))
+#define MLB ((float*)(WSB() + WS_ML))
+#define MKP() Ptrs P; P.x = KIN(0); P.mixg = KIN(1); P.w_in = KIN(2); P.b_f = KIN(3); P.lng = KIN(4); P.lnb = KIN(5); P.w_s = KIN(6); P.b_s = KIN(7); \
+    P.outg = KIN(8); P.w_out = KIN(9); P.ffng = KIN(10); P.w_gu = KIN(11); P.w_d = KIN(12); P.fing = KIN(13); P.out = P_OUT; P.ws = WSB()
     constexpr size_t QS = (size_t)S_ * 512;
     const int lo = args.ph_lo, hi = args.ph_hi;
     { LAS unsigned* misc = (LAS unsigned*)(L + 147456 - 8); if (threadIdx.x < 2) misc[threadIdx.x] = 0u; __syncthreads(); }
-    XcdBarrier xbar = xcd_barrier_post(ctl + CW_BAR, (volatile LAS unsigned*)(L + 147456 - 8));
+    XcdBarrier xbar = xcd_barrier_post((unsigned*)(WSB() + WS_CTL) + CW_BAR, (volatile LAS unsigned*)(L + 147456 - 8));
     int ph = 0;
 #define RUN() (ph >= lo && ph < hi)
 #ifdef PROBE_SYNC
@@ -804,86 +838,94 @@
 #endif
 
 #ifndef NO_P0
-    if (RUN()) { IDS(); for (int rp = 0; rp < REPS; ++rp) phase_prep(P, L, gw, NGW, wave, lane); }
+    if (RUN()) { IDS(); MKP(); for (int rp = 0; rp < REPS; ++rp) phase_prep(P, L, 0, 1, gw, NGW, wave, lane); }
 #endif
     SEAM();
 #ifndef NO_P0
-    if (RUN()) { IDS(); for (int rp = 0; rp < REPS; ++rp) phase_rowstats<0>(P.x, XB, RSTD, wf, P.b_f, LOGF, nullptr, nullptr, gw, NGW, lane); }
+    if (RUN()) { IDS(); for (int rp = 0; rp < REPS; ++rp) phase_rowstats<1>(KIN(0), XB, RSSM, nullptr, nullptr, gw, NGW, lane); }
 #endif
     SEAM();
     for (int l = 0; l < NL; ++l) {
 #ifndef NO_INPROJ
         if (RUN()) {
-            if (bx >= G - NHD) { IDS(); for (int rp = 0; rp < REPS; ++rp) cumsum_head(LOGF, C2A, bx - (G - NHD), L, tid); }
+            { IDS(); unsigned long long* rz = RSSF; if (bx < 256 && tid < 64) { unsigned zlo = 0u; asm volatile("" : "+v"(zlo)); rz[bx * 64 + tid] = (unsigned long long)zlo; }     }
             pg8::Gemm g{XB, WinT + (size_t)l * NIN * DMOD, S_, NIN, DMOD}; pg8::StaticOrder So; So.init(S_, NIN, G, bx);
-            pg8::EpiInProj E{QKVZ, QS, RSTD, ctl + CW_KMAX + l * 16};
+            pg8::EpiInProj E{QKVZ, QS, RSSM, ctl + CW_KMAX + l * 16, KIN(3) + l * 8, LOGF};
             pg8::gemm_phase<pg8::EpiInProj, pg8::StaticOrder, true, true>(L, g, So, E);
+        }
+#endif
+        SEAM();
+#ifndef NO_MERGE
+        if (RUN()) {
+            IDS();
+            if (bx >= G - NHD) { for (int rp = 0; rp < REPS; ++rp) cumsum_head(LOGF, C2A, bx - (G - NHD), L, tid); }
         }
 #endif
         SEAM();
 #ifndef NO_ATTN
         if (RUN()) {
             IDS(); LAS unsigned* bc = (LAS unsigned*)(L + 147456 - 64);
+            unsigned* const ctlp = ctl; unsigned char* const wsp = WSB();
+            for (int rp = 0; rp < REPS; ++rp)
+            for (;;) {
+                if (tid == 0) bc[0] = atomicAdd(ctlp + CW_SGUQ + (rp * NL + l) * 64, 1u);
+                __syncthreads(); const unsigned u = bc[0]; __syncthreads();
+                if (u >= (unsigned)(S_ / 128)) break;
+                bf16r* const qkvz = (bf16r*)(wsp + WS_QKVZ);
+                sgu_item((int)u, qkvz + 3 * QS, qkvz + 4 * QS, (bf16r*)(wsp + WS_MG), KIN(4) + l * 512, KIN(5) + l * 512, KIN(6) + (size_t)l * 8 * 128 * 128, KIN(7) + l * 8 * 128, L, wave, lane);
+            }
             for (int rp = 0; rp < REPA; ++rp)
             for (int qi = 0; qi < NHD; ++qi) { const int h = (bx + qi) & 7;
-                const float kn = sqrtf((__uint_as_float(ctl[CW_KMAX + l * 16 + 2 * h]) + __uint_as_float(ctl[CW_KMAX + l * 16 + 2 * h + 1])) * 1.02f);
+                const float kn = sqrtf((__uint_as_float(ctlp[CW_KMAX + l * 16 + 2 * h]) + __uint_as_float(ctlp[CW_KMAX + l * 16 + 2 * h + 1])) * 1.02f);
                 for (;;) {
-                    if (tid == 0) bc[0] = atomicAdd(ctl + ((rp * NL + l) * NHD + h) * 64, 1u);
+                    if (tid == 0) bc[0] = atomicAdd(ctlp + ((rp * NL + l) * NHD + h) * 64, 1u);
                     __syncthreads(); const unsigned u = bc[0]; __syncthreads();
                     if (u >= 160u) break;
                     int qb, jc;
                     if (u < 64u) { qb = 63 - (int)(u >> 2); jc = (int)(u & 3u); } else if (u < 112u) { const int v = (int)u - 64; qb = 47 - v / 3; jc = v % 3; }
                     else if (u < 144u) { const int v = (int)u - 112; qb = 31 - (v >> 1); jc = v & 1; } else { qb = 15 - ((int)u - 144); jc = 0; }
-                    attn_body::fox_unit2<8>(h, qb, jc, kn, (const attn_body::bf16*)QKVZ, (const attn_body::bf16*)(QKVZ + QS), (const attn_body::bf16*)(QKVZ + 2 * QS),
-                                            (attn_body::bf16*)(jc == 0 ? OB : OP1 + (size_t)(jc - 1) * QS), MLB + (size_t)jc * S_ * 16, C2A + (size_t)h * S_, (char*)lds, (float*)(lds + 147456 - 48));
+                    bf16r* const qkvz = (bf16r*)(wsp + WS_QKVZ);
+                    attn_body::fox_unit2<8>(h, qb, jc, kn, (const attn_body::bf16*)qkvz, (const attn_body::bf16*)(qkvz + QS), (const attn_body::bf16*)(qkvz + 2 * QS),
+                                            (attn_body::bf16*)(jc == 0 ? (bf16r*)(wsp + WS_O) : (bf16r*)(wsp + WS_OP) + (size_t)(jc - 1) * QS), (float*)(wsp + WS_ML) + (size_t)jc * S_ * 16, (float*)(wsp + WS_C2) + (size_t)h * S_, (char*)lds, (float*)(lds + 147456 - 48));
                 } }
         }
 #endif
         SEAM();
 #ifndef NO_MERGE
-        if (RUN()) {
-            IDS(); for (int rp = 0; rp < REPS; ++rp) for (int it = vcu; it < 2 * (S_ / 128); it += G) {
-                if (it < S_ / 128) sgu_item(it, QKVZ + 3 * QS, QKVZ + 4 * QS, MG, P.lng + l * 512, P.lnb + l * 512, P.w_s + (size_t)l * 8 * 128 * 128, P.b_s + l * 8 * 128, L, wave, lane);
-                else combine_item(it - S_ / 128, OB, OP1, MLB, MG, wave, lane); }
-        }
+        if (RUN()) { IDS(); for (int rp = 0; rp < REPS; ++rp) for (int it = vcu; it < S_ / 64; it += G) combine_item(it, OB, OP1, MLB, MG, wave, lane); }
 #endif
         SEAM();
 #ifndef NO_OUTPROJ
         if (RUN()) {
+            { IDS(); unsigned long long* rz = RSSM; if (bx < 256 && tid < 64) { unsigned zlo = 0u; asm volatile("" : "+v"(zlo)); rz[bx * 64 + tid] = (unsigned long long)zlo; }     }
             pg8::Gemm g{MG, WoutT + (size_t)l * DMOD * DMOD, S_, DMOD, DMOD}; pg8::StaticOrder So; So.init(S_, DMOD, G, bx);
-            pg8::EpiResid E{l == 0 ? P.x : P.out, P.out};
+            float* const po = P_OUT; pg8::EpiResid E{l == 0 ? KIN(0) : (const float*)po, po, XB, RSSF};
             pg8::gemm_phase<pg8::EpiResid, pg8::StaticOrder, true, true>(L, g, So, E);
         }
-#endif
-        SEAM();
-#ifndef NO_RS1
-        if (RUN()) { IDS(); for (int rp = 0; rp < REPS; ++rp) phase_rowstats<1>(P.out, XB, RSTD, nullptr, nullptr, nullptr, nullptr, nullptr, gw, NGW, lane); }
 #endif
         SEAM();
 #ifndef NO_GU
         if (RUN()) {
             pg8::Gemm g{XB, WguT + (size_t)l * NGU * DMOD, S_, NGU, DMOD}; pg8::StaticOrder So; So.init(S_, NGU, G, bx);
-            pg8::EpiSwiGLU E{HB, RSTD};
+            pg8::EpiSwiGLU E{HB, RSSF};
             pg8::gemm_phase<pg8::EpiSwiGLU, pg8::StaticOrder, true, true>(L, g, So, E);
+            if (l + 1 < NL) { IDS(); MKP(); if (G == 256) { if (bx >= 128) phase_prep(P, L, l + 1, l + 2, (bx - 128) * 8 + wave, 1024, wave, lane); } else phase_prep(P, L, l + 1, l + 2, gw, NGW, wave, lane); }
         }
 #endif
         SEAM();
 #ifndef NO_DOWN
         if (RUN()) {
             pg8::Gemm g{HB, WdT + (size_t)l * DMOD * DFF, S_, DMOD, DFF}; pg8::StaticOrder So; So.init(S_, DMOD, G, bx);
-            pg8::EpiResid E{P.out, P.out};
+            float* const po = P_OUT; pg8::EpiResid E{po, po, XB, RSSM};
             pg8::gemm_phase<pg8::EpiResid, pg8::StaticOrder, true, true>(L, g, So, E);
         }
 #endif
         SEAM();
+    }
 #ifndef NO_RSN
-        if (RUN()) { IDS();
-            if (l + 1 < NL) for (int rp = 0; rp < REPS; ++rp) phase_rowstats<0>(P.out, XB, RSTD, wf + (size_t)(l + 1) * 8 * DMOD, P.b_f + (l + 1) * 8, LOGF, nullptr, nullptr, gw, NGW, lane);
-            else phase_rowstats<2>(P.out, nullptr, nullptr, nullptr, nullptr, nullptr, P.fing, P.out, gw, NGW, lane);
-        }
-#endif
-        SEAM();
-    }
+    if (RUN()) { IDS(); float* const po = P_OUT; phase_rowstats<2>(po, nullptr, nullptr, KIN(13), po, gw, NGW, lane); }
+#endif
+    SEAM();
 #undef RUN
 #undef SEAM
 }
@@ -898,6 +940,7 @@
         if (hipOccupancyMaxActiveBlocksPerMultiprocessor(&per_cu, (const void*)fox_fwd, 512, LDS_BYTES) != hipSuccess || per_cu < 1) { fprintf(stderr, "kernel_launch: occupancy query says %d\n", per_cu); per_cu = 1; }
         (void)hipGetLastError();
         grid = cus * per_cu;
+        if (grid < 256) { fprintf(stderr, "kernel_launch: this kernel needs a resident grid of at least 256 workgroups, got %d\n", grid); grid = -1; return; }
         fprintf(stderr, "kernel_launch: grid %d (cus %d x %d)\n", grid, cus, per_cu);
     }
     if (grid < 0) return;
```

Result: faster. 3.240 ms (-2.0%).
